# Kernel optimization log

Hardware: AMD Instinct MI355X
Metric: run time of the kernel (lower is better)

Reference implementation:

```python
"""Hybrid bidirectional encoder layer (Hymba-style parallel head groups).

One combined input projection feeds two token mixers that read the same
pre-RMSNormed input:
  A) differential attention (4 heads, two softmax maps per head, learned lambda)
  B) windowed grouped-query attention (8 q heads / 2 kv heads, +-128 window,
     learned per-head sink logit), evaluated in banded 128-query blocks.
Both mixers use QK RMS-norm and a shared T5 relative-position bias table
(32 bidirectional log-spaced buckets, one column per attention head).
Their outputs are concatenated and sent through one output projection.
The channel mixer is a gated MLP with a centred depthwise conv (width 3)
on the gate branch before SiLU.

Inputs : x_prompt (BATCH, SEQ, D_MODEL), x_sample (DEC_BATCH, DEC_SEQ, D_MODEL)
Outputs: (y_prompt (BATCH, SEQ, D_MODEL), y_sample (DEC_BATCH, DEC_SEQ, D_MODEL))
"""
import math
import jax, jax.numpy as jnp
from jax import lax

D_MODEL = 1024
BATCH = 8
SEQ = 2048
DEPTH = 1
DEC_BATCH = 16
DEC_SEQ = 2048

HEAD_DIM = 64
DIFF_HEADS = 4
WIN_HEADS = 8
WIN_KV_HEADS = 2
WIN_GROUP = WIN_HEADS // WIN_KV_HEADS
WINDOW = 128
BLOCK = 128
N_BUCKETS = 32
MAX_DISTANCE = 128
N_BIAS_HEADS = DIFF_HEADS + WIN_HEADS
D_FF = 2816
CONV_WIDTH = 3
EPS = 1e-6
NEG_INF = -1e30

DIFF_QK_W = DIFF_HEADS * 2 * HEAD_DIM
DIFF_V_W = DIFF_HEADS * 2 * HEAD_DIM
WIN_Q_W = WIN_HEADS * HEAD_DIM
WIN_KV_W = WIN_KV_HEADS * HEAD_DIM
D_IN = 2 * DIFF_QK_W + DIFF_V_W + WIN_Q_W + 2 * WIN_KV_W
D_MIX = DIFF_V_W + WIN_Q_W
SPLIT_POINTS = (DIFF_QK_W, 2 * DIFF_QK_W, 2 * DIFF_QK_W + DIFF_V_W,
                2 * DIFF_QK_W + DIFF_V_W + WIN_Q_W,
                2 * DIFF_QK_W + DIFF_V_W + WIN_Q_W + WIN_KV_W)


def rms_norm(x, g):
    xf = x.astype(jnp.float32)
    y = xf * lax.rsqrt(jnp.mean(xf * xf, axis=-1, keepdims=True) + EPS)
    return (y * g.astype(jnp.float32)).astype(x.dtype)


def rel_bucket(rel):
    """T5 bidirectional relative-position bucket; rel = key_pos - query_pos."""
    nb = N_BUCKETS // 2
    max_exact = nb // 2
    ret = jnp.where(rel > 0, nb, 0)
    n = jnp.abs(rel)
    nf = jnp.maximum(n, 1).astype(jnp.float32)
    large = max_exact + (jnp.log(nf / max_exact) / math.log(MAX_DISTANCE / max_exact)
                         * (nb - max_exact)).astype(jnp.int32)
    large = jnp.minimum(large, nb - 1)
    return ret + jnp.where(n < max_exact, n, large)


def diff_attention(q, k, v, bias_table, lam):
    """q,k: (B,S,H,2,D) normed; v: (B,S,H,2D). Dense bidirectional, swept in query blocks."""
    B, S = q.shape[0], q.shape[1]
    nb = S // BLOCK
    scale = HEAD_DIM ** -0.5
    table = bias_table[:, :DIFF_HEADS]
    kpos = jnp.arange(S)
    qb = q.reshape(B, nb, BLOCK, DIFF_HEADS, 2, HEAD_DIM).transpose(1, 0, 2, 3, 4, 5)
    lam32 = lam.astype(jnp.float32)

    def one_block(args):
        n, qblk = args
        qpos = n * BLOCK + jnp.arange(BLOCK)
        bias = table[rel_bucket(kpos[None, :] - qpos[:, None])]
        s = jnp.einsum('bqhmd,bkhmd->bhmqk', qblk, k).astype(jnp.float32) * scale
        s = s + bias.transpose(2, 0, 1)[None, :, None].astype(jnp.float32)
        p = jax.nn.softmax(s, axis=-1)
        a = p[:, :, 0] - lam32 * p[:, :, 1]
        return jnp.einsum('bhqk,bkhe->bqhe', a.astype(v.dtype), v)

    out = lax.map(one_block, (jnp.arange(nb), qb))
    return out.transpose(1, 0, 2, 3, 4).reshape(B, S, DIFF_HEADS, 2 * HEAD_DIM)


def window_attention(q, k, v, bias_table, sink):
    """q: (B,S,HQ,D); k,v: (B,S,HKV,D). Banded blocks, +-WINDOW, sink logit per head."""
    B, S = q.shape[0], q.shape[1]
    nb = S // BLOCK
    scale = HEAD_DIM ** -0.5
    qb = q.reshape(B, nb, BLOCK, WIN_KV_HEADS, WIN_GROUP, HEAD_DIM)

    def band(t):
        tp = jnp.pad(t, ((0, 0), (BLOCK, BLOCK), (0, 0), (0, 0)))
        tp = tp.reshape(B, nb + 2, BLOCK, WIN_KV_HEADS, HEAD_DIM)
        return jnp.concatenate([tp[:, :-2], tp[:, 1:-1], tp[:, 2:]], axis=2)

    kb, vb = band(k), band(v)
    qi = jnp.arange(BLOCK)
    kj = jnp.arange(3 * BLOCK) - BLOCK
    rel = kj[None, :] - qi[:, None]
    bias = bias_table[rel_bucket(rel)][..., DIFF_HEADS:]
    bias = bias.transpose(2, 0, 1).reshape(WIN_KV_HEADS, WIN_GROUP, BLOCK, 3 * BLOCK)
    kpos = jnp.arange(nb)[:, None] * BLOCK + kj[None, :]
    valid = ((jnp.abs(rel) <= WINDOW)[None]
             & (kpos >= 0)[:, None, :] & (kpos < S)[:, None, :])
    s = jnp.einsum('bnqhgd,bnkhd->bnhgqk', qb, kb).astype(jnp.float32) * scale
    s = s + bias[None, None].astype(jnp.float32)
    s = jnp.where(valid[None, :, None, None], s, NEG_INF)
    sink_col = jnp.broadcast_to(
        sink.astype(jnp.float32).reshape(1, 1, WIN_KV_HEADS, WIN_GROUP, 1, 1),
        s.shape[:-1] + (1,))
    p = jax.nn.softmax(jnp.concatenate([s, sink_col], axis=-1), axis=-1)[..., :-1]
    out = jnp.einsum('bnhgqk,bnkhd->bnqhgd', p.astype(v.dtype), vb)
    return out.reshape(B, S, WIN_HEADS * HEAD_DIM)


def dwconv_centered(u, w, b):
    """Depthwise conv over positions, width CONV_WIDTH, centred, zero padded. u: (B,S,C)."""
    S = u.shape[1]
    pad = CONV_WIDTH // 2
    up = jnp.pad(u, ((0, 0), (pad, pad), (0, 0)))
    return sum(up[:, i:i + S] * w[i] for i in range(CONV_WIDTH)) + b


def encoder_layer(x, layer_idx, norm_attn_g, w_in, diff_q_norm_g, diff_k_norm_g,
                  diff_lambda_q1, diff_lambda_k1, diff_lambda_q2, diff_lambda_k2,
                  diff_subln_g, win_q_norm_g, win_k_norm_g, win_sink, rel_bias,
                  w_out, norm_ffn_g, w_gate, w_up, conv_w, conv_b, w_down):
    B, S = x.shape[0], x.shape[1]
    h = rms_norm(x, norm_attn_g)
    proj = h @ w_in
    dq, dk, dv, wq, wk, wv = jnp.split(proj, SPLIT_POINTS, axis=-1)

    dq = rms_norm(dq.reshape(B, S, DIFF_HEADS, 2, HEAD_DIM), diff_q_norm_g)
    dk = rms_norm(dk.reshape(B, S, DIFF_HEADS, 2, HEAD_DIM), diff_k_norm_g)
    dv = dv.reshape(B, S, DIFF_HEADS, 2 * HEAD_DIM)
    lam_init = 0.8 - 0.6 * math.exp(-0.3 * layer_idx)
    lam = (jnp.exp(jnp.sum(diff_lambda_q1.astype(jnp.float32) * diff_lambda_k1.astype(jnp.float32)))
           - jnp.exp(jnp.sum(diff_lambda_q2.astype(jnp.float32) * diff_lambda_k2.astype(jnp.float32)))
           + lam_init)
    o_a = diff_attention(dq, dk, dv, rel_bias, lam)
    o_a = (rms_norm(o_a, diff_subln_g) * (1.0 - lam_init)).reshape(B, S, DIFF_V_W)

    wq = rms_norm(wq.reshape(B, S, WIN_HEADS, HEAD_DIM), win_q_norm_g)
    wk = rms_norm(wk.reshape(B, S, WIN_KV_HEADS, HEAD_DIM), win_k_norm_g)
    wv = wv.reshape(B, S, WIN_KV_HEADS, HEAD_DIM)
    o_b = window_attention(wq, wk, wv, rel_bias, win_sink)

    x = x + jnp.concatenate([o_a, o_b], axis=-1) @ w_out

    h = rms_norm(x, norm_ffn_g)
    u = dwconv_centered(h @ w_gate, conv_w, conv_b)
    x = x + (jax.nn.silu(u) * (h @ w_up)) @ w_down
    return x


def setup_inputs(seed: int = 0) -> dict:
    key = jax.random.key(seed)
    ks = jax.random.split(key, 22)
    f32 = jnp.float32

    def nrm(k, shape, scale):
        return jax.random.normal(k, shape, f32) * scale

    def gain(k, shape):
        return 1.0 + 0.05 * jax.random.normal(k, shape, f32)

    return {
        'x_prompt': nrm(ks[0], (BATCH, SEQ, D_MODEL), 1.0),
        'x_sample': nrm(ks[1], (DEC_BATCH, DEC_SEQ, D_MODEL), 1.0),
        'norm_attn_g': gain(ks[2], (DEPTH, D_MODEL)),
        'w_in': nrm(ks[3], (DEPTH, D_MODEL, D_IN), D_MODEL ** -0.5),
        'diff_q_norm_g': gain(ks[4], (DEPTH, HEAD_DIM)),
        'diff_k_norm_g': gain(ks[5], (DEPTH, HEAD_DIM)),
        'diff_lambda_q1': nrm(ks[6], (DEPTH, HEAD_DIM), 0.1),
        'diff_lambda_k1': nrm(ks[7], (DEPTH, HEAD_DIM), 0.1),
        'diff_lambda_q2': nrm(ks[8], (DEPTH, HEAD_DIM), 0.1),
        'diff_lambda_k2': nrm(ks[9], (DEPTH, HEAD_DIM), 0.1),
        'diff_subln_g': gain(ks[10], (DEPTH, 2 * HEAD_DIM)),
        'win_q_norm_g': gain(ks[11], (DEPTH, HEAD_DIM)),
        'win_k_norm_g': gain(ks[12], (DEPTH, HEAD_DIM)),
        'win_sink': nrm(ks[13], (DEPTH, WIN_HEADS), 0.5),
        'rel_bias': nrm(ks[14], (N_BUCKETS, N_BIAS_HEADS), 0.5),
        'w_out': nrm(ks[15], (DEPTH, D_MIX, D_MODEL), D_MIX ** -0.5),
        'norm_ffn_g': gain(ks[16], (DEPTH, D_MODEL)),
        'w_gate': nrm(ks[17], (DEPTH, D_MODEL, D_FF), D_MODEL ** -0.5),
        'w_up': nrm(ks[18], (DEPTH, D_MODEL, D_FF), D_MODEL ** -0.5),
        'conv_w': nrm(ks[19], (DEPTH, CONV_WIDTH, D_FF), CONV_WIDTH ** -0.5),
        'conv_b': nrm(ks[20], (DEPTH, D_FF), 0.02),
        'w_down': nrm(ks[21], (DEPTH, D_FF, D_MODEL), D_FF ** -0.5),
    }


def reference(x_prompt, x_sample, norm_attn_g, w_in, diff_q_norm_g, diff_k_norm_g,
              diff_lambda_q1, diff_lambda_k1, diff_lambda_q2, diff_lambda_k2,
              diff_subln_g, win_q_norm_g, win_k_norm_g, win_sink, rel_bias,
              w_out, norm_ffn_g, w_gate, w_up, conv_w, conv_b, w_down):
    def run(x):
        for l in range(DEPTH):
            x = encoder_layer(
                x, l, norm_attn_g[l], w_in[l], diff_q_norm_g[l], diff_k_norm_g[l],
                diff_lambda_q1[l], diff_lambda_k1[l], diff_lambda_q2[l], diff_lambda_k2[l],
                diff_subln_g[l], win_q_norm_g[l], win_k_norm_g[l], win_sink[l], rel_bias,
                w_out[l], norm_ffn_g[l], w_gate[l], w_up[l], conv_w[l], conv_b[l], w_down[l])
        return x

    y_prompt = run(x_prompt)
    y_sample = run(x_sample)
    return (y_prompt, y_sample)
```

## Files before the change

kernel.hip:

```cpp
#include <hip/hip_runtime.h>
#include <hip/hip_bf16.h>
#include <cstdio>
#include <cstdint>

#ifndef MK_N_LAUNCHES
#define MK_N_LAUNCHES 1
#endif

#define LAS __attribute__((address_space(3)))
#define GAS __attribute__((address_space(1)))
typedef unsigned short bf16_t;
typedef short bf16x8 __attribute__((ext_vector_type(8)));
typedef short s16x4 __attribute__((ext_vector_type(4)));
typedef float f32x2 __attribute__((ext_vector_type(2)));
typedef float f32x4 __attribute__((ext_vector_type(4)));
typedef float f32x16 __attribute__((ext_vector_type(16)));
typedef unsigned u32x2 __attribute__((ext_vector_type(2)));
typedef unsigned u32x4 __attribute__((ext_vector_type(4)));
typedef __bf16 bf16x2_t __attribute__((ext_vector_type(2)));

constexpr int DM = 1024, SEQ = 2048, NSEQ = 24, NTOK = NSEQ * SEQ, TOK_P = 8 * SEQ;
constexpr int DIN = 2304, DFF = 2816;
constexpr int C_DQ = 0, C_DK = 512, C_DV = 1024, C_WQ = 1536, C_WK = 2048, C_WV = 2176;
constexpr int NBH = 12;
constexpr float EPS = 1e-6f, LOG2E = 1.4426950408889634f, QSCALE = 0.125f * LOG2E;
constexpr float LAM_INIT = 0.2f;
constexpr int NWAVES = 8;

__device__ __forceinline__ unsigned cvtpk(float lo, float hi) { f32x2 v = {lo, hi}; bf16x2_t b = __builtin_convertvector(v, bf16x2_t); return __builtin_bit_cast(unsigned, b); }
__device__ __forceinline__ u32x4 pack8(f32x4 a, f32x4 b) { u32x4 w; w.x = cvtpk(a[0], a[1]); w.y = cvtpk(a[2], a[3]); w.z = cvtpk(b[0], b[1]); w.w = cvtpk(b[2], b[3]); return w; }
__device__ __forceinline__ float dot4(f32x4 a) { return (a[0] * a[0] + a[1] * a[1]) + (a[2] * a[2] + a[3] * a[3]); }

__device__ __forceinline__ unsigned q4(float a, float b, float c, float d) {
    const unsigned ua = __float_as_uint(a + 12582912.0f), ub = __float_as_uint(b + 12582912.0f), uc = __float_as_uint(c + 12582912.0f), ud = __float_as_uint(d + 12582912.0f);
    return (ua & 0xffu) | ((ub & 0xffu) << 8) | ((uc & 0xffu) << 16) | (ud << 24);
}
__device__ __forceinline__ unsigned f8x4(float a, float b, float c, float d) {
    int w = 0;
    w = __builtin_amdgcn_cvt_pk_fp8_f32(__builtin_amdgcn_fmed3f(a, -448.f, 448.f), __builtin_amdgcn_fmed3f(b, -448.f, 448.f), w, false);
    w = __builtin_amdgcn_cvt_pk_fp8_f32(__builtin_amdgcn_fmed3f(c, -448.f, 448.f), __builtin_amdgcn_fmed3f(d, -448.f, 448.f), w, true);
    return (unsigned)w;
}
constexpr float ACT8_SCALE = 8.0f, W8_TOP = 224.0f;
namespace pg8 {
constexpr int BM = 256, BK = 64, HALF = 128, HTB = HALF * BK * 2, STAGE_BYTES = 8 * HTB, NXCD = 8, WGM = 8;
__host__ __device__ __forceinline__ int lds_byte(int r, int c) { const int st = (r >> 4) * 2 + (c >> 5), rr = r & 15, cc = c & 31, ob = rr * 64 + cc * 2; return st * 1024 + (ob ^ (((ob >> 9) & 1) << 5)); }
__host__ __device__ __forceinline__ void stage_rc(int b, int& R, int& C) { const int st = b / 1024, sb = b % 1024, swz = sb ^ (((sb >> 9) & 1) << 5); R = (st >> 1) * 16 + swz / 64; C = (st & 1) * 32 + (swz % 64) / 2; }
__host__ __device__ __forceinline__ int perm32(int rho) { const int n = rho >> 4, i = rho & 15; return 8 * (i >> 2) + 4 * n + (i & 3); }

typedef int v4i32_t __attribute__((ext_vector_type(4)));
struct Unit { int pm, pn; };
struct Gemm { const bf16_t* A; const bf16_t* Bt; int K; int arows; };

struct StaticOrder {
    int nM, nN, nwg, G, c, rev;
    __device__ void init(int nM_, int nN_, int G_, int c_, int rev_ = 0) { nM = nM_; nN = nN_; nwg = nM * nN; G = G_; c = c_; rev = rev_; }
    __device__ bool next(int i, Unit& u) const {
        const int nr = (nwg - c + G - 1) / G; if (i >= nr) return false;
        const long L = (long)(rev ? nr - 1 - i : i) * G + c;
        int wgid = (int)L; { const int q = nwg / NXCD, r = nwg % NXCD, xcd = wgid % NXCD, off = wgid / NXCD; wgid = (xcd < r ? xcd * (q + 1) : r * (q + 1) + (xcd - r) * q) + off; }
        const int nig = WGM * nN, gid = wgid / nig, fm = gid * WGM, gsz = (nM - fm) < WGM ? (nM - fm) : WGM;
        u.pm = fm + ((wgid % nig) % gsz); u.pn = (wgid % nig) / gsz; return true;
    }
};


struct EpiProj {
    static constexpr bool PERM = true;
    bf16_t* P; const LAS float* gl; const float* fx; const float* swm;
    __device__ __forceinline__ void pre(const Unit& u, int wid, int lane_) const {
        int lane = lane_; asm volatile("" : "+v"(lane));
        if (wid >= 4) __builtin_amdgcn_global_load_lds((const unsigned*)(fx + u.pm * BM + 64 * (wid - 4) + lane), (LAS unsigned*)((LAS char*)gl + 1024 + (wid - 4) * 256), 4, 0, 0);
        if (wid == 2) __builtin_amdgcn_global_load_lds((const unsigned*)(swm + u.pn * 256 + lane * 4), (LAS unsigned*)((LAS char*)gl + 2048), 16, 0, 0);
    }
    __device__ __forceinline__ void operator()(const f32x4 (&acc)[2][2][4][2], const Unit& u, int wr, int wc, int fr, int fq, int lane) const {
        int fql = fq; asm volatile("" : "+v"(fql));
        f32x4 csw[2][2];
#pragma unroll
        for (int bj = 0; bj < 2; ++bj)
#pragma unroll
            for (int n = 0; n < 2; ++n) csw[bj][n] = *(const LAS f32x4*)(gl + 512 + 128 * bj + 32 * wc + 8 * fql + 4 * n) * (1.0f / 127.0f);
        const int gidx = u.pn * 4 + wc;
        int gsel = -1; float sc = 1.f;
        if (gidx < 8) { gsel = 0; sc = QSCALE; } else if (gidx < 16) { gsel = 1; } else if (gidx < 24) { } else if (gidx < 32) { gsel = 2; sc = QSCALE; } else if (gidx < 34) { gsel = 3; }
        const bool nrm = gsel >= 0; const LAS float* gain = gl + (nrm ? gsel : 0) * 64;
        f32x4 gv[2][2];
#pragma unroll
        for (int bj = 0; bj < 2; ++bj)
#pragma unroll
            for (int n = 0; n < 2; ++n) gv[bj][n] = nrm ? *(const LAS f32x4*)(gain + 32 * bj + 8 * fq + 4 * n) * sc : (f32x4){1.f, 1.f, 1.f, 1.f};
        bf16_t* base = P + (size_t)(u.pm * BM + wr * 64 + fr) * DIN + gidx * 64 + 8 * fq;
#pragma unroll
        for (int ai = 0; ai < 2; ++ai)
#pragma unroll
            for (int m = 0; m < 4; ++m) {
                const float fxr = gl[256 + ai * HALF + wr * 64 + m * 16 + fr];
                f32x4 v00 = __builtin_convertvector(__builtin_bit_cast(v4i32_t, acc[ai][0][m][0]), f32x4) * (csw[0][0] * fxr), v01 = __builtin_convertvector(__builtin_bit_cast(v4i32_t, acc[ai][0][m][1]), f32x4) * (csw[0][1] * fxr);
                f32x4 v10 = __builtin_convertvector(__builtin_bit_cast(v4i32_t, acc[ai][1][m][0]), f32x4) * (csw[1][0] * fxr), v11 = __builtin_convertvector(__builtin_bit_cast(v4i32_t, acc[ai][1][m][1]), f32x4) * (csw[1][1] * fxr);
                float rn = 1.f;
                if (nrm) { float ss = (dot4(v00) + dot4(v01)) + (dot4(v10) + dot4(v11)); ss += __shfl_xor(ss, 16); ss += __shfl_xor(ss, 32); rn = __builtin_amdgcn_rsqf(ss * (1.0f / 64.0f) + EPS); }
                v00 = v00 * rn * gv[0][0]; v01 = v01 * rn * gv[0][1]; v10 = v10 * rn * gv[1][0]; v11 = v11 * rn * gv[1][1];
                bf16_t* rowp = base + (size_t)(ai * HALF + m * 16) * DIN;
                const u32x4 pa = pack8(v00, v01), pb = pack8(v10, v11);
                u32x4 px; px.x = (unsigned)__builtin_amdgcn_mov_dpp((int)pb.x, 0x128, 0xf, 0xf, true); px.y = (unsigned)__builtin_amdgcn_mov_dpp((int)pb.y, 0x128, 0xf, 0xf, true);
                px.z = (unsigned)__builtin_amdgcn_mov_dpp((int)pb.z, 0x128, 0xf, 0xf, true); px.w = (unsigned)__builtin_amdgcn_mov_dpp((int)pb.w, 0x128, 0xf, 0xf, true);
                const bool hi8 = (fr & 8) != 0;
                bf16_t* r1p = base + (size_t)(ai * HALF + m * 16 - (hi8 ? 8 : 0)) * DIN + (hi8 ? 32 : 0);
                bf16_t* r2p = base + (size_t)(ai * HALF + m * 16 + (hi8 ? 0 : 8)) * DIN + (hi8 ? 0 : 32);
                *(u32x4*)(r1p) = hi8 ? px : pa; *(u32x4*)(r2p) = hi8 ? pa : px;
            }
    }
};

struct EpiOut {
    static constexpr bool PERM = true;
    const signed char* xq0; const float* __restrict__ sx0; float* __restrict__ sx1; LAS float* xl;
    signed char* x1q; float* fa; float* xs; unsigned* cnt;
    __device__ __forceinline__ void pre(const Unit&, int, int) const {}
    __device__ __forceinline__ void operator()(f32x4 (&acc)[2][2][4][2], const Unit& u, int wr, int wc, int fr, int fq, int lane) const {
        asm volatile("" : "+v"(fr), "+v"(fq));
        const int rowbase = u.pm * BM;
        const int col0 = u.pn * BM + wc * 64 + 8 * fq;
#pragma unroll
        for (int ai = 0; ai < 2; ++ai) {
            u32x2 xv[4][2]; float s0[4];
#pragma unroll
            for (int m = 0; m < 4; ++m) { const size_t row = (size_t)(rowbase + ai * HALF + wr * 64 + m * 16 + fr); const signed char* xr = xq0 + row * DM + col0;
                s0[m] = sx0[row];
#pragma unroll
                for (int bj = 0; bj < 2; ++bj) xv[m][bj] = *(const u32x2*)(xr + bj * 32); }
#pragma unroll
            for (int m = 0; m < 4; ++m) {
                const int rl = ai * HALF + wr * 64 + m * 16 + fr; float s = 0.f, am = 0.f;
#pragma unroll
                for (int bj = 0; bj < 2; ++bj) {
                    const int wx = (int)xv[m][bj].x, wy = (int)xv[m][bj].y; f32x4 x0, x1;
                    x0[0] = (float)((wx << 24) >> 24); x0[1] = (float)((wx << 16) >> 24); x0[2] = (float)((wx << 8) >> 24); x0[3] = (float)(wx >> 24);
                    x1[0] = (float)((wy << 24) >> 24); x1[1] = (float)((wy << 16) >> 24); x1[2] = (float)((wy << 8) >> 24); x1[3] = (float)(wy >> 24);
                    const f32x4 o0 = x0 * s0[m] + acc[ai][bj][m][0], o1 = x1 * s0[m] + acc[ai][bj][m][1];
                    acc[ai][bj][m][0] = o0; acc[ai][bj][m][1] = o1;
#pragma unroll
                    for (int i = 0; i < 4; ++i) am = __builtin_fmaxf(am, __builtin_fmaxf(__builtin_fabsf(o0[i]), __builtin_fabsf(o1[i])));
                    s += dot4(o0) + dot4(o1); }
                s += __shfl_xor(s, 16); s += __shfl_xor(s, 32);
                am = __builtin_fmaxf(am, __shfl_xor(am, 16)); am = __builtin_fmaxf(am, __shfl_xor(am, 32));
                if (fq == 0) { xl[rl * 8 + wc] = s; xl[rl * 8 + 4 + wc] = am; }
            }
        }
        asm volatile("s_waitcnt lgkmcnt(0)" ::: "memory"); __builtin_amdgcn_s_barrier(); asm volatile("" ::: "memory");
        const int t = (wr * 4 + wc) * 64 + lane;
        if (t < 256) {
            const f32x4 q = *(const LAS f32x4*)(xl + t * 8), a4 = *(const LAS f32x4*)(xl + t * 8 + 4);
            float* sl = xs + ((size_t)(rowbase + t) * 4 + u.pn) * 2;
            __hip_atomic_store(sl, (q[0] + q[1]) + (q[2] + q[3]), __ATOMIC_RELAXED, __HIP_MEMORY_SCOPE_AGENT);
            __hip_atomic_store(sl + 1, __builtin_fmaxf(__builtin_fmaxf(a4[0], a4[1]), __builtin_fmaxf(a4[2], a4[3])), __ATOMIC_RELAXED, __HIP_MEMORY_SCOPE_AGENT);
            asm volatile("s_waitcnt vmcnt(0)" ::: "memory");
            if (lane == 0) (void)__hip_atomic_fetch_add(cnt + u.pm, 1u, __ATOMIC_RELAXED, __HIP_MEMORY_SCOPE_AGENT);
        }
        if (t < 64) {
            unsigned sp = 0; while (__builtin_amdgcn_readfirstlane(__hip_atomic_load(cnt + u.pm, __ATOMIC_RELAXED, __HIP_MEMORY_SCOPE_AGENT)) < 16u) { __builtin_amdgcn_s_sleep(1); if (++sp > (1u << 22)) break; }
        }
        asm volatile("s_waitcnt lgkmcnt(0)" ::: "memory"); __builtin_amdgcn_s_barrier(); asm volatile("" ::: "memory");
        if (t < 256) {
            const float* sl = xs + (size_t)(rowbase + t) * 8; float ss = 0.f, am = 0.f;
#pragma unroll
            for (int j = 0; j < 4; ++j) { ss += __hip_atomic_load(sl + 2 * j, __ATOMIC_RELAXED, __HIP_MEMORY_SCOPE_AGENT); am = __builtin_fmaxf(am, __hip_atomic_load(sl + 2 * j + 1, __ATOMIC_RELAXED, __HIP_MEMORY_SCOPE_AGENT)); }
            xl[2048 + t] = am > 0.f ? 127.0f / am : 0.f;
            if (u.pn == 0) { fa[rowbase + t] = __builtin_amdgcn_rsqf(ss * (1.0f / DM) + EPS) * am * (1.0f / 127.0f); sx1[rowbase + t] = am * (1.0f / 127.0f); }
        }
        asm volatile("s_waitcnt lgkmcnt(0)" ::: "memory"); __builtin_amdgcn_s_barrier(); asm volatile("" ::: "memory");
#pragma unroll
        for (int ai = 0; ai < 2; ++ai)
#pragma unroll
            for (int m = 0; m < 4; ++m) { const int rl = ai * HALF + wr * 64 + m * 16 + fr; const float inv = xl[2048 + rl];
                signed char* qp = x1q + (size_t)(rowbase + rl) * DM + col0;
#pragma unroll
                for (int bj = 0; bj < 2; ++bj) { const f32x4 b0 = acc[ai][bj][m][0] * inv, b1 = acc[ai][bj][m][1] * inv;
                    u32x2 o; o.x = q4(b0[0], b0[1], b0[2], b0[3]); o.y = q4(b1[0], b1[1], b1[2], b1[3]);
                    *(u32x2*)(qp + 32 * bj) = o; } }
    }
};

__device__ __forceinline__ float dpp8(float x) { return __builtin_bit_cast(float, __builtin_amdgcn_mov_dpp(__builtin_bit_cast(int, x), 0x128, 0xf, 0xf, true)); }
struct EpiDown {
    static constexpr bool PERM = true;
    const signed char* __restrict__ x1q; const float* __restrict__ sx1; float* __restrict__ out; const float* __restrict__ wmx;
    __device__ __forceinline__ void pre(const Unit&, int, int) const {}
    __device__ __forceinline__ void operator()(const f32x4 (&acc)[2][2][4][2], const Unit& u, int wr, int wc, int fr, int fq, int lane) const {
        asm volatile("" : "+v"(fr), "+v"(fq));
        const int col0 = u.pn * BM + wc * 32 + 8 * fq; const bool hi8 = (fr & 8) != 0;
        f32x4 cs[2][2];
#pragma unroll
        for (int bj = 0; bj < 2; ++bj)
#pragma unroll
            for (int n = 0; n < 2; ++n) cs[bj][n] = *(const f32x4*)(wmx + col0 + bj * HALF + 4 * n) * (1.0f / (W8_TOP * ACT8_SCALE));
#pragma unroll
        for (int ai = 0; ai < 2; ++ai) {
            u32x2 w[4][2]; float sx[4];
#pragma unroll
            for (int m = 0; m < 4; ++m) { const size_t row = (size_t)(u.pm * BM + ai * HALF + wr * 64 + m * 16 + fr); const size_t off = row * DM + col0;
                sx[m] = sx1[row];
#pragma unroll
                for (int bj = 0; bj < 2; ++bj) w[m][bj] = *(const u32x2*)(x1q + off + bj * HALF); }
#pragma unroll
            for (int m = 0; m < 4; ++m) { const size_t off = (size_t)(u.pm * BM + ai * HALF + wr * 64 + m * 16 + fr) * DM + col0;
#pragma unroll
                for (int bj = 0; bj < 2; ++bj) { const int wx = (int)w[m][bj].x, wy = (int)w[m][bj].y;
                    f32x4 r0, r1;
                    r0[0] = (float)((wx << 24) >> 24) * sx[m]; r0[1] = (float)((wx << 16) >> 24) * sx[m]; r0[2] = (float)((wx << 8) >> 24) * sx[m]; r0[3] = (float)(wx >> 24) * sx[m];
                    r1[0] = (float)((wy << 24) >> 24) * sx[m]; r1[1] = (float)((wy << 16) >> 24) * sx[m]; r1[2] = (float)((wy << 8) >> 24) * sx[m]; r1[3] = (float)(wy >> 24) * sx[m];
                    const f32x4 q0 = r0 + acc[ai][bj][m][0] * cs[bj][0], q1 = r1 + acc[ai][bj][m][1] * cs[bj][1];
                    f32x4 qx; qx[0] = dpp8(q1[0]); qx[1] = dpp8(q1[1]); qx[2] = dpp8(q1[2]); qx[3] = dpp8(q1[3]);
                    const long d1 = hi8 ? (long)(4 - 8 * DM) : 0, d2 = hi8 ? 0 : (long)(4 + 8 * DM);
                    __builtin_nontemporal_store(hi8 ? qx : q0, (f32x4*)(out + off + bj * HALF + d1)); __builtin_nontemporal_store(hi8 ? q0 : qx, (f32x4*)(out + off + bj * HALF + d2)); } } }
    }
};

template <int CTRL> __device__ __forceinline__ float dppz(float x) { return __builtin_bit_cast(float, __builtin_amdgcn_update_dpp(0, __builtin_bit_cast(int, x), CTRL, 0xf, 0xf, true)); }
struct EpiFfn {
    static constexpr bool PERM = true;
    unsigned char* act; const float* fa; const float* swm; const float* cw; const float* cb; LAS float* xl;
    __device__ __forceinline__ void pre(const Unit& u, int wid, int lane_) const {
        int lane = lane_; asm volatile("" : "+v"(lane));
        const int tok0 = 254 * u.pm - 1;
        if (wid >= 4) { int tok = tok0 + 64 * (wid - 4) + lane; tok = tok < 0 ? 0 : (tok > NTOK - 1 ? NTOK - 1 : tok);
            __builtin_amdgcn_global_load_lds((const unsigned*)(fa + tok), (LAS unsigned*)((LAS char*)xl + 4096 + (wid - 4) * 256), 4, 0, 0); }
        if (wid == 2) __builtin_amdgcn_global_load_lds((const unsigned*)(swm + u.pn * 256 + lane * 4), (LAS unsigned*)((LAS char*)xl + 5120), 16, 0, 0);
        if (wid < 2) { const float* src = (wid == 0 ? (lane < 32 ? cw : cw + DFF) : (lane < 32 ? cw + 2 * DFF : cb)) + u.pn * 128 + (lane & 31) * 4;
            __builtin_amdgcn_global_load_lds((const unsigned*)src, (LAS unsigned*)((LAS char*)xl + 20480 + wid * 1024), 16, 0, 0); }
    }
    template <int AI, int M, bool MASK>
    __device__ __forceinline__ void conv_rows(const f32x4 (&acc)[2][2][4][2], const f32x4 (&w0)[2], const f32x4 (&w1)[2], const f32x4 (&w2)[2], const f32x4 (&bb)[2],
                                              int tok, int rl, int G, int xc, int fr, int ch0) const {
        const bool pcut = MASK && (tok & (SEQ - 1)) == 0, ncut = MASK && (tok & (SEQ - 1)) == SEQ - 1;
        f32x4 r0, r1;
#pragma unroll
        for (int n = 0; n < 2; ++n) { f32x4 res;
            f32x4 ex = (f32x4){0.f, 0.f, 0.f, 0.f};
            if (M == 0) { if (G > 0) ex = *(const LAS f32x4*)(xl + (2 * (G - 1) + 1) * 128 + xc + 4 * n); ex = fr == 0 ? ex : (f32x4){0.f, 0.f, 0.f, 0.f}; }
            if (M == 3) { if (G < 3) ex = *(const LAS f32x4*)(xl + (2 * (G + 1)) * 128 + xc + 4 * n); ex = fr == 15 ? ex : (f32x4){0.f, 0.f, 0.f, 0.f}; }
#pragma unroll
            for (int i = 0; i < 4; ++i) {
                const float own = acc[AI][0][M][n][i];
                float pr = dppz<0x111>(own);
                pr += (M > 0) ? dppz<0x10F>(acc[AI][0][M > 0 ? M - 1 : 0][n][i]) : ex[i];
                float nx = dppz<0x101>(own);
                nx += (M < 3) ? dppz<0x11F>(acc[AI][0][M < 3 ? M + 1 : 3][n][i]) : ex[i];
                if (MASK) { pr = pcut ? 0.f : pr; nx = ncut ? 0.f : nx; }
                const float uc = fmaf(w0[n][i], pr, fmaf(w1[n][i], own, fmaf(w2[n][i], nx, bb[n][i])));
                const float sg = uc * __builtin_amdgcn_rcpf(1.0f + __builtin_amdgcn_exp2f(-LOG2E * uc));
                res[i] = sg * acc[AI][1][M][n][i] * ACT8_SCALE;
            }
            if (n == 0) r0 = res; else r1 = res; }
        if (rl != 0 && rl != 255 && tok < NTOK) { u32x2 o; o.x = f8x4(r0[0], r0[1], r0[2], r0[3]); o.y = f8x4(r1[0], r1[1], r1[2], r1[3]); *(u32x2*)(act + (size_t)tok * DFF + ch0) = o; }
    }
    __device__ __forceinline__ void operator()(f32x4 (&acc)[2][2][4][2], const Unit& u, int wr, int wc, int fr, int fq, int lane) const {
        const int ch0 = u.pn * 128 + wc * 32 + 8 * fq;
        const int tok0 = 254 * u.pm - 1;
        int fql = fq; asm volatile("" : "+v"(fql));
        const int xc = wc * 32 + 8 * fql;
        f32x4 su[2];
#pragma unroll
        for (int n = 0; n < 2; ++n) su[n] = *(const LAS f32x4*)(xl + 1280 + 128 + xc + 4 * n) * (1.0f / 127.0f);
#pragma unroll
        for (int ai = 0; ai < 2; ++ai)
#pragma unroll
            for (int m = 0; m < 4; ++m) { const float rs = xl[1024 + ai * HALF + wr * 64 + m * 16 + fr];
#pragma unroll
                for (int n = 0; n < 2; ++n) { const f32x4 rsu = su[n] * rs;
                    acc[ai][0][m][n] = __builtin_convertvector(__builtin_bit_cast(v4i32_t, acc[ai][0][m][n]), f32x4) * rs;
                    acc[ai][1][m][n] = __builtin_convertvector(__builtin_bit_cast(v4i32_t, acc[ai][1][m][n]), f32x4) * rsu; } }
#pragma unroll
        for (int ai = 0; ai < 2; ++ai) { const int G = 2 * ai + wr;
            if (fr == 0) { *(LAS f32x4*)(xl + (2 * G) * 128 + xc) = acc[ai][0][0][0]; *(LAS f32x4*)(xl + (2 * G) * 128 + xc + 4) = acc[ai][0][0][1]; }
            if (fr == 15) { *(LAS f32x4*)(xl + (2 * G + 1) * 128 + xc) = acc[ai][0][3][0]; *(LAS f32x4*)(xl + (2 * G + 1) * 128 + xc + 4) = acc[ai][0][3][1]; } }
        asm volatile("s_waitcnt lgkmcnt(0)" ::: "memory"); __builtin_amdgcn_s_barrier(); asm volatile("" ::: "memory"); __builtin_amdgcn_sched_barrier(0);
        f32x4 w0[2], w1[2], w2[2], bb[2];
#pragma unroll
        for (int n = 0; n < 2; ++n) { const LAS float* wl = xl + 5120 + xc + 4 * n; const f32x4 sgc = *(const LAS f32x4*)(xl + 1280 + xc + 4 * n) * (1.0f / 127.0f);
            w0[n] = *(const LAS f32x4*)(wl) * sgc; w1[n] = *(const LAS f32x4*)(wl + 128) * sgc; w2[n] = *(const LAS f32x4*)(wl + 256) * sgc; bb[n] = *(const LAS f32x4*)(wl + 384); }
#define FFN_ROWS(AI, M) do { const int tb_ = tok0 + AI * HALF + wr * 64 + M * 16; const int G_ = 2 * AI + wr; \
        conv_rows<AI, M, true>(acc, w0, w1, w2, bb, tb_ + fr, AI * HALF + wr * 64 + M * 16 + fr, G_, xc, fr, ch0); \
        if ((M) & 1) __builtin_amdgcn_sched_barrier(0); } while (0)
        FFN_ROWS(0, 0); FFN_ROWS(0, 1); FFN_ROWS(0, 2); FFN_ROWS(0, 3); FFN_ROWS(1, 0); FFN_ROWS(1, 1); FFN_ROWS(1, 2); FFN_ROWS(1, 3);
#undef FFN_ROWS
    }
};

typedef int v8i32_t __attribute__((ext_vector_type(8)));
template <class Epi, class Sched, bool ALIGN_EPI = true, bool SP2 = true, int QM = 0>
__device__ __forceinline__ void gemm_phase(LAS unsigned char* lds, const Gemm g, const Sched& S, const Epi& E) {
    const int tid = threadIdx.x, wid = __builtin_amdgcn_readfirstlane(tid >> 6), lane = tid & 63, wr = wid >> 2, wc = wid & 3, fr = lane & 15, fq = lane >> 4;
    const int K = g.K, nt = K / BK;
    unsigned voffA[2], voffB[2];
#pragma unroll
    for (int i = 0; i < 2; ++i) { int R, C; stage_rc(tid * 16 + i * 8192, R, C); const int Rb = Epi::PERM ? ((R & ~31) + perm32(R & 31)) : R;
        voffA[i] = (unsigned)(R * K + C) * 2u; voffB[i] = (unsigned)(Rb * K + C) * 2u; }
    const size_t kstep = (size_t)(BK * 2);
    const size_t hstep = (size_t)HALF * K * 2;
    const size_t tstepB = 2 * hstep;
    const size_t tstepA = (size_t)g.arows * K * 2;
    const unsigned ldsw = (unsigned)wid * 1024u;
    const int aoff = lds_byte(wr * 64 + fr, fq * 8), boff = lds_byte(wc * 32 + fr, fq * 8);
#define PG8_SA(b, h) (((b) * 2 + (h)) * HTB)
#define PG8_SB(b, h) ((4 + (b) * 2 + (h)) * HTB)
#define PG8_STAGE(bufoff, gbase, voff) do { _Pragma("unroll") for (int _i = 0; _i < 2; ++_i) \
        __builtin_amdgcn_global_load_lds((const unsigned*)((const char*)(gbase) + (voff)[_i]), (LAS unsigned*)(lds + (bufoff) + ldsw + _i * 8192), 16, 0, 0); } while (0)
#define PG8_LDA(dst, b, h) do { _Pragma("unroll") for (int m = 0; m < 4; ++m) _Pragma("unroll") for (int k = 0; k < 2; ++k) dst[m][k] = *(const LAS bf16x8*)(lds + PG8_SA(b, h) + aoff + m * 2048 + k * 1024); } while (0)
#define PG8_LDB(dst, b, h) do { _Pragma("unroll") for (int n = 0; n < 2; ++n) _Pragma("unroll") for (int k = 0; k < 2; ++k) dst[n][k] = *(const LAS bf16x8*)(lds + PG8_SB(b, h) + boff + n * 2048 + k * 1024); } while (0)
#define PG8_MMA(ai, bj, At, Bt) do { __builtin_amdgcn_s_setprio(1); \
    if constexpr (QM == 2) { _Pragma("unroll") for (int m = 0; m < 4; ++m) _Pragma("unroll") for (int n = 0; n < 2; ++n) { \
        const v8i32_t b8_ = __builtin_shufflevector(__builtin_bit_cast(v4i32_t, Bt[n][0]), __builtin_bit_cast(v4i32_t, Bt[n][1]), 0, 1, 2, 3, 4, 5, 6, 7), a8_ = __builtin_shufflevector(__builtin_bit_cast(v4i32_t, At[m][0]), __builtin_bit_cast(v4i32_t, At[m][1]), 0, 1, 2, 3, 4, 5, 6, 7); \
        asm volatile("v_mfma_scale_f32_16x16x128_f8f6f4 %0, %1, %2, %0, %3, %3 op_sel_hi:[0,0,0]" : "+v"(acc[ai][bj][m][n]) : "v"(b8_), "v"(a8_), "v"(one8)); } } \
    else _Pragma("unroll") for (int m = 0; m < 4; ++m) _Pragma("unroll") for (int n = 0; n < 2; ++n) _Pragma("unroll") for (int k = 0; k < 2; ++k) \
        { if constexpr (QM == 1) acc[ai][bj][m][n] = __builtin_bit_cast(f32x4, __builtin_amdgcn_mfma_i32_16x16x64_i8(__builtin_bit_cast(v4i32_t, Bt[n][k]), __builtin_bit_cast(v4i32_t, At[m][k]), __builtin_bit_cast(v4i32_t, acc[ai][bj][m][n]), 0, 0, 0)); \
          else acc[ai][bj][m][n] = __builtin_amdgcn_mfma_f32_16x16x32_bf16(Bt[n][k], At[m][k], acc[ai][bj][m][n], 0, 0, 0); } __builtin_amdgcn_s_setprio(0); } while (0)
#define PG8_WAIT_V(n) asm volatile("s_waitcnt vmcnt(" #n ")" ::: "memory")
#define PG8_WAIT_L(n) asm volatile("s_waitcnt lgkmcnt(" #n ")" ::: "memory")
#define PG8_BAR __builtin_amdgcn_s_barrier()
#define PG8_SCHED __builtin_amdgcn_sched_barrier(0)
    Unit cur, nxt; int ui = 0;
    if (!S.next(0, cur)) return;
    const int one8 = 0x7f7f7f7f;
    f32x4 acc[2][2][4][2];
#pragma unroll
    for (int a = 0; a < 2; ++a)
#pragma unroll
        for (int b = 0; b < 2; ++b)
#pragma unroll
            for (int m = 0; m < 4; ++m)
#pragma unroll
                for (int n = 0; n < 2; ++n) acc[a][b][m][n] = (f32x4){0.f, 0.f, 0.f, 0.f};
    bf16x8 At[4][2], B0[2][2], B1[2][2];
    const char* cA = (const char*)g.A + (size_t)cur.pm * tstepA; const char* cB = (const char*)g.Bt + (size_t)cur.pn * tstepB;
    if constexpr (SP2) {
        PG8_STAGE(PG8_SB(0, 0), cB, voffB); PG8_STAGE(PG8_SB(0, 1), cB + hstep, voffB); PG8_STAGE(PG8_SA(0, 0), cA, voffA); PG8_STAGE(PG8_SA(0, 1), cA + hstep, voffA);
        if (wr == 1) PG8_BAR;
        PG8_WAIT_V(2); PG8_BAR;
        PG8_STAGE(PG8_SB(1, 0), cB + kstep, voffB); PG8_STAGE(PG8_SA(1, 0), cA + kstep, voffA); PG8_STAGE(PG8_SB(1, 1), cB + hstep + kstep, voffB);
        PG8_WAIT_V(6); PG8_BAR;
    } else {
        PG8_STAGE(PG8_SB(0, 0), cB, voffB); PG8_STAGE(PG8_SA(0, 0), cA, voffA); PG8_STAGE(PG8_SB(0, 1), cB + hstep, voffB); PG8_STAGE(PG8_SA(0, 1), cA + hstep, voffA);
        if (wr == 1) PG8_BAR;
        PG8_WAIT_V(4); PG8_BAR;
        PG8_STAGE(PG8_SB(1, 0), cB + kstep, voffB); PG8_STAGE(PG8_SA(1, 0), cA + kstep, voffA); PG8_STAGE(PG8_SB(1, 1), cB + hstep + kstep, voffB);
        PG8_WAIT_V(6); PG8_BAR;
    }
    for (;;) {
        const bool has_next = S.next(ui + 1, nxt);
        const char* nA = has_next ? (const char*)g.A + (size_t)nxt.pm * tstepA : cA; const char* nB = has_next ? (const char*)g.Bt + (size_t)nxt.pn * tstepB : cB;
        for (int t = 0; t < nt; t += 2) {
            const bool last = (t == nt - 2);
            const char* a1 = cA + (size_t)(t + 1) * kstep;
            const char* a2 = last ? nA : cA + (size_t)(t + 2) * kstep; const char* b2 = last ? nB : cB + (size_t)(t + 2) * kstep;
            const char* a3 = a2 + kstep; const char* b3 = b2 + kstep;
            if (last) E.pre(cur, wid, lane);
            if constexpr (SP2) {
            PG8_LDB(B0, 0, 0); PG8_LDB(B1, 0, 1); PG8_SCHED; PG8_LDA(At, 0, 0); PG8_STAGE(PG8_SA(1, 1), a1 + hstep, voffA);
            PG8_WAIT_V(8); PG8_WAIT_L(0); PG8_BAR; PG8_MMA(0, 0, At, B0); PG8_MMA(0, 1, At, B1); PG8_BAR; PG8_SCHED;
            PG8_LDA(At, 0, 1); PG8_STAGE(PG8_SB(0, 0), b2, voffB); PG8_STAGE(PG8_SB(0, 1), b2 + hstep, voffB); PG8_STAGE(PG8_SA(0, 0), a2, voffA);
            PG8_WAIT_V(8); PG8_WAIT_L(0); PG8_BAR; PG8_MMA(1, 0, At, B0); PG8_MMA(1, 1, At, B1); PG8_BAR; PG8_SCHED;
            PG8_LDB(B0, 1, 0); PG8_LDB(B1, 1, 1); PG8_SCHED; PG8_LDA(At, 1, 0); PG8_STAGE(PG8_SA(0, 1), a2 + hstep, voffA);
            PG8_WAIT_V(8); PG8_WAIT_L(0); PG8_BAR; PG8_MMA(0, 0, At, B0); PG8_MMA(0, 1, At, B1); PG8_BAR; PG8_SCHED;
            PG8_LDA(At, 1, 1); PG8_STAGE(PG8_SB(1, 0), b3, voffB); PG8_STAGE(PG8_SB(1, 1), b3 + hstep, voffB); PG8_STAGE(PG8_SA(1, 0), a3, voffA);
            PG8_WAIT_V(8); PG8_WAIT_L(0); PG8_BAR; PG8_MMA(1, 0, At, B0); PG8_MMA(1, 1, At, B1); PG8_BAR; PG8_SCHED;
            } else {
            PG8_LDB(B0, 0, 0); PG8_SCHED; PG8_LDA(At, 0, 0); PG8_STAGE(PG8_SA(1, 1), a1 + hstep, voffA);
            PG8_WAIT_L(8); PG8_BAR; PG8_WAIT_L(0); PG8_MMA(0, 0, At, B0); PG8_BAR; PG8_SCHED;
            PG8_LDB(B1, 0, 1); PG8_STAGE(PG8_SB(0, 0), b2, voffB);
            PG8_BAR; PG8_WAIT_L(0); PG8_MMA(0, 1, At, B1); PG8_BAR;
            PG8_LDA(At, 0, 1); PG8_STAGE(PG8_SA(0, 0), a2, voffA);
            PG8_BAR; PG8_WAIT_L(0); PG8_MMA(1, 0, At, B0); PG8_BAR; PG8_SCHED;
            PG8_STAGE(PG8_SB(0, 1), b2 + hstep, voffB);
            PG8_WAIT_V(6); PG8_BAR; PG8_MMA(1, 1, At, B1); PG8_BAR;
            PG8_LDB(B0, 1, 0); PG8_SCHED; PG8_LDA(At, 1, 0); PG8_STAGE(PG8_SA(0, 1), a2 + hstep, voffA);
            PG8_WAIT_L(8); PG8_BAR; PG8_WAIT_L(0); PG8_MMA(0, 0, At, B0); PG8_BAR; PG8_SCHED;
            PG8_LDB(B1, 1, 1); PG8_STAGE(PG8_SB(1, 0), b3, voffB);
            PG8_BAR; PG8_WAIT_L(0); PG8_MMA(0, 1, At, B1); PG8_BAR;
            PG8_LDA(At, 1, 1); PG8_STAGE(PG8_SA(1, 0), a3, voffA);
            PG8_BAR; PG8_WAIT_L(0); PG8_MMA(1, 0, At, B0); PG8_BAR; PG8_SCHED;
            PG8_STAGE(PG8_SB(1, 1), b3 + hstep, voffB);
            PG8_WAIT_V(6); PG8_BAR; PG8_MMA(1, 1, At, B1); PG8_BAR;
            }
        }
        if constexpr (ALIGN_EPI) { if (wr == 0) PG8_BAR; }
        E(acc, cur, wr, wc, fr, fq, lane);
        if (!has_next) break;
#pragma unroll
        for (int a = 0; a < 2; ++a)
#pragma unroll
            for (int b = 0; b < 2; ++b)
#pragma unroll
                for (int m = 0; m < 4; ++m)
#pragma unroll
                    for (int n = 0; n < 2; ++n) acc[a][b][m][n] = (f32x4){0.f, 0.f, 0.f, 0.f};
        cur = nxt; cA = nA; cB = nB; ++ui;
        if constexpr (ALIGN_EPI) { if (wr == 1) PG8_BAR; }
    }
    PG8_WAIT_V(0);
    if constexpr (!ALIGN_EPI) { if (wr == 0) PG8_BAR; }
    PG8_BAR;
#undef PG8_SA
#undef PG8_SB
#undef PG8_STAGE
#undef PG8_LDA
#undef PG8_LDB
#undef PG8_MMA
#undef PG8_WAIT_V
#undef PG8_WAIT_L
#undef PG8_BAR
#undef PG8_SCHED
}
}

namespace att {
constexpr int PITCH = DIN;
#define SBAR() __builtin_amdgcn_sched_barrier(0)
#define KSW(row, colB) ((row) * 128 + ((colB) ^ ((((row) >> 1) & 7) << 4)))
__device__ __forceinline__ int crow(int r, int hi) { return (r & 3) + 8 * (r >> 2) + 4 * hi; }
__device__ __forceinline__ int rel_bucket(int rel) {
    const int n = rel < 0 ? -rel : rel; int v;
    if (n < 8) v = n; else { v = 2 + (31 - __clz(n * n)); v = v > 15 ? 15 : v; }
    return (rel > 0 ? 16 : 0) + v;
}
constexpr float THR = 5.0f;

__device__ __forceinline__ void partialSM(f32x16& p0, f32x16& p1, float off, float& m_reg, float& alpha) {
    float pmax = p0[0];
#pragma unroll
    for (int r = 1; r < 16; ++r) pmax = fmaxf(pmax, p0[r]);
#pragma unroll
    for (int r = 0; r < 16; ++r) pmax = fmaxf(pmax, p1[r]);
    { auto rr = __builtin_amdgcn_permlane32_swap(__float_as_uint(pmax), __float_as_uint(pmax), false, false);
      pmax = fmaxf(__uint_as_float(rr[0]), __uint_as_float(rr[1])); }
    pmax += off;
    if (__builtin_expect(__all(pmax - m_reg <= THR), 1)) { alpha = 1.f; }
    else { const float mn = fmaxf(m_reg, pmax); alpha = __builtin_amdgcn_exp2f(m_reg - mn); m_reg = mn; }
    const float sub = off - m_reg;
#pragma unroll
    for (int r = 0; r < 16; ++r) { p0[r] += sub; p1[r] += sub; }
#pragma unroll
    for (int r = 0; r < 16; ++r) p0[r] = __builtin_amdgcn_exp2f(p0[r]);
}
__device__ __forceinline__ void finishSM(f32x16& p0, f32x16& p1, float alpha, float& l_reg, bf16x8& pa0, bf16x8& pa1, bf16x8& pa2, bf16x8& pa3) {
#pragma unroll
    for (int r = 0; r < 16; ++r) p1[r] = __builtin_amdgcn_exp2f(p1[r]);
    float ps = 0;
#pragma unroll
    for (int r = 0; r < 16; ++r) ps += p0[r];
#pragma unroll
    for (int r = 0; r < 16; ++r) ps += p1[r];
    { auto rr = __builtin_amdgcn_permlane32_swap(__float_as_uint(ps), __float_as_uint(ps), false, false);
      ps = __uint_as_float(rr[0]) + __uint_as_float(rr[1]); }
    l_reg = l_reg * alpha + ps;
#define PK4(P, BASE, OUT) do { unsigned a0 = cvtpk(P[BASE + 0], P[BASE + 1]), a1 = cvtpk(P[BASE + 2], P[BASE + 3]);   \
    unsigned b0 = cvtpk(P[BASE + 4], P[BASE + 5]), b1 = cvtpk(P[BASE + 6], P[BASE + 7]);                              \
    auto r0 = __builtin_amdgcn_permlane32_swap(a0, b0, false, false); auto r1 = __builtin_amdgcn_permlane32_swap(a1, b1, false, false); \
    u32x4 w = {r0[0], r1[0], r0[1], r1[1]}; OUT = __builtin_bit_cast(bf16x8, w); } while (0)
    PK4(p0, 0, pa0); PK4(p0, 8, pa1); PK4(p1, 0, pa2); PK4(p1, 8, pa3);
#undef PK4
}
__device__ __forceinline__ void qkt64(f32x16& p0, f32x16& p1, const LAS char* Ks, const bf16x8* qr, int r32, int hi) {
#pragma unroll
    for (int d0 = 0; d0 < 4; ++d0) { const int cb = (d0 * 16 + hi * 8) * 2;
        const bf16x8 b0 = *(const LAS bf16x8*)(Ks + KSW(r32, cb));
        const bf16x8 b1 = *(const LAS bf16x8*)(Ks + KSW(r32, cb) + 4096);
        p0 = __builtin_amdgcn_mfma_f32_32x32x16_bf16(b0, qr[d0], p0, 0, 0, 0); p1 = __builtin_amdgcn_mfma_f32_32x32x16_bf16(b1, qr[d0], p1, 0, 0, 0); }
}
template <int NCB> __device__ __forceinline__ int v_st(int k, int c) { const int kk = (k & ~0xC) | ((k & 4) << 1) | ((k & 8) >> 1); return ((kk >> 3) * NCB + (c >> 5)) * 512 + ((kk & 7) * 32 + (c & 31)) * 2; }
__device__ __forceinline__ int v_rd_base(int lane) { return ((lane & 3) << 3) | (((lane >> 2) & 3) << 6) | (((lane >> 4) & 1) << 5) | (((lane >> 5) & 1) << 8); }
template <int NCB> constexpr int v_rd_off(int d0, int ks, int half) { return d0 * 512 + ks * (NCB * 1024) + half * (NCB * 512); }
template <int OFF> __device__ __forceinline__ s16x4 tr_read(int vb) { s16x4 r; asm volatile("ds_read_b64_tr_b16 %0, %1 offset:%2" : "=&v"(r) : "v"(vb), "i"(OFF) : "memory"); return r; }
template <int NCB, int D0> __device__ __forceinline__ void pv_one(f32x16& od, int vb, bf16x8 pa0, bf16x8 pa1, bf16x8 pa2, bf16x8 pa3) {
    const s16x4 l0 = tr_read<v_rd_off<NCB>(D0, 0, 0)>(vb), h0 = tr_read<v_rd_off<NCB>(D0, 0, 1)>(vb), l1 = tr_read<v_rd_off<NCB>(D0, 1, 0)>(vb), h1 = tr_read<v_rd_off<NCB>(D0, 1, 1)>(vb);
    const s16x4 l2 = tr_read<v_rd_off<NCB>(D0, 2, 0)>(vb), h2 = tr_read<v_rd_off<NCB>(D0, 2, 1)>(vb), l3 = tr_read<v_rd_off<NCB>(D0, 3, 0)>(vb), h3 = tr_read<v_rd_off<NCB>(D0, 3, 1)>(vb);
    asm volatile("s_waitcnt lgkmcnt(0)" ::: "memory"); SBAR();
#define PK(L, H) (bf16x8){L[0], L[1], L[2], L[3], H[0], H[1], H[2], H[3]}
    od = __builtin_amdgcn_mfma_f32_32x32x16_bf16(pa0, PK(l0, h0), od, 0, 0, 0);
    od = __builtin_amdgcn_mfma_f32_32x32x16_bf16(pa1, PK(l1, h1), od, 0, 0, 0);
    od = __builtin_amdgcn_mfma_f32_32x32x16_bf16(pa2, PK(l2, h2), od, 0, 0, 0);
    od = __builtin_amdgcn_mfma_f32_32x32x16_bf16(pa3, PK(l3, h3), od, 0, 0, 0);
#undef PK
}

constexpr int D_V = 0, D_K = 49152, D_WS = 81920, D_TB = 83968, D_ST = 86016, D_END = D_ST + 65536;
constexpr int NT = SEQ / 64;

typedef short v4i16_t __attribute__((ext_vector_type(4)));
__device__ __forceinline__ s16x4 vtr(const LAS char* p) { return __builtin_bit_cast(s16x4, __builtin_amdgcn_ds_read_tr16_b64_v4i16((LAS v4i16_t*)p)); }
#define PIN(x) asm volatile("" : "+v"(x))
#define MX3(a, b, c) __builtin_fmaxf(__builtin_fmaxf((a), (b)), (c))
#define EX(v) __builtin_amdgcn_exp2f(v)
#define MFMA32(a, b, c) __builtin_amdgcn_mfma_f32_32x32x16_bf16((a), (b), (c), 0, 0, 0)
constexpr float THRL = 6.0f;
__device__ __forceinline__ float rowmax32(const f32x16& C0, const f32x16& C1) {
    float a = MX3(C0[0], C0[1], C1[0]), b = MX3(C0[2], C0[3], C1[1]); a = MX3(a, C1[2], C1[3]);
#pragma unroll
    for (int r = 4; r < 16; r += 4) { a = MX3(a, C0[r], C0[r + 1]); b = MX3(b, C0[r + 2], C0[r + 3]); a = MX3(a, C1[r], C1[r + 1]); b = MX3(b, C1[r + 2], C1[r + 3]); }
    float rm = __builtin_fmaxf(a, b);
    auto rr = __builtin_amdgcn_permlane32_swap(__float_as_uint(rm), __float_as_uint(rm), false, false);
    return __builtin_fmaxf(__uint_as_float(rr[0]), __uint_as_float(rr[1]));
}
__device__ __forceinline__ void diff_pass(f32x16 (&o)[4], float& l_out, const bf16_t* Qw, const bf16_t* __restrict__ Kh, const bf16_t* __restrict__ Vh,
                                          LAS char* lds, int qa, float cL, float cR) {
    const int tid = threadIdx.x, wid = __builtin_amdgcn_readfirstlane(tid >> 6), lane = tid & 63, r32 = lane & 31, hi = lane >> 5;
    LAS char* V_lds = lds + D_V; LAS char* K_lds = lds + D_K;
    LAS float* wsf = (LAS float*)(lds + D_WS) + wid * 64 + 32;
    const LAS float* tb = (const LAS float*)(lds + D_TB);
#pragma unroll
    for (int d = 0; d < 4; ++d) o[d] = f32x16{};
    bf16x8 qr[4];
#pragma unroll
    for (int d0 = 0; d0 < 4; ++d0) qr[d0] = *(const bf16x8*)(Qw + d0 * 16);
#pragma unroll
    for (int d0 = 0; d0 < 4; ++d0) PIN(qr[d0]);
    const bf16_t* ksrc; const bf16_t* vsrc0;
    { const int row = wid * 8 + (lane >> 3), pos = lane & 7;
      ksrc = Kh + (long)row * PITCH + ((pos ^ ((row >> 1) & 7)) * 8);
      vsrc0 = Vh + (long)row * PITCH + ((pos ^ (((row >> 1) & 1) << 2)) * 8); }
    const LAS char* kq[4];
    { const int sw = (r32 >> 1) & 7;
#pragma unroll
      for (int d0 = 0; d0 < 4; ++d0) kq[d0] = K_lds + r32 * 128 + (((2 * d0 + hi) ^ sw) << 4); }
    const LAS char* vpe; const LAS char* vpo;
    { const int q = (lane & 15) >> 2, p = lane & 3, g = (lane >> 4) & 1, sw = (q >> 1) & 1;
      vpe = V_lds + (4 * hi + q) * 128 + sw * 64 + g * 32 + p * 8; vpo = V_lds + (4 * hi + q) * 128 + (sw ^ 1) * 64 + g * 32 + p * 8; }
#define DMA_K(j, ko) __builtin_amdgcn_global_load_lds((const unsigned*)(ksrc + (long)(j) * 64 * PITCH), (LAS unsigned*)(K_lds + (ko) + wid * 1024), 16, 0, 0)
#define DMA_V(j, vo) do { __builtin_amdgcn_global_load_lds((const unsigned*)(vsrc0 + (long)(j) * 64 * PITCH), (LAS unsigned*)(V_lds + (vo) + wid * 1024), 16, 0, 0); \
    __builtin_amdgcn_global_load_lds((const unsigned*)(vsrc0 + 64 + (long)(j) * 64 * PITCH), (LAS unsigned*)(V_lds + (vo) + 8192 + wid * 1024), 16, 0, 0); } while (0)
#define WAIT_BAR(N) do { asm volatile("s_waitcnt vmcnt(" #N ") lgkmcnt(0)" ::: "memory"); __builtin_amdgcn_s_barrier(); asm volatile("" ::: "memory"); } while (0)
    float mhat, l_reg = 0.f; bool resc = false;
    f32x16 pA0, pA1, pB0, pB1;
    bf16x8 kf[4]; s16x4 vlo[6], vhi[6]; u32x4 pw0, pw1, pw2, pw3;
#define KRD(i, KS) do { kf[(i) & 3] = *(const LAS bf16x8*)(kq[(i) >> 1] + (KS) + ((i) & 1) * 4096); } while (0)
    WAIT_BAR(0);
    DMA_K(0, 0); DMA_K(1, 8192); DMA_V(0, 0); DMA_K(2, 16384); DMA_K(3, 24576); DMA_V(1, 16384);
    WAIT_BAR(7);
    {
        float off0 = 0.f; const int d_ = -qa;
        if (d_ <= -154) { pA0 = f32x16{}; pA1 = f32x16{}; off0 = cL; }
        else { const LAS float* t_ = tb + (d_ + 256 + 4 * hi - r32);
#pragma unroll
            for (int r = 0; r < 16; ++r) { pA0[r] = t_[(r & 3) + 8 * (r >> 2)]; pA1[r] = t_[32 + (r & 3) + 8 * (r >> 2)]; } }
#pragma unroll
        for (int d0 = 0; d0 < 4; ++d0) { const bf16x8 k0_ = *(const LAS bf16x8*)(kq[d0]), k1_ = *(const LAS bf16x8*)(kq[d0] + 4096);
            pA0 = MFMA32(k0_, qr[d0], pA0); pA1 = MFMA32(k1_, qr[d0], pA1); }
        const float rm = rowmax32(pA0, pA1);
        mhat = rm + off0;
#pragma unroll
        for (int r = 0; r < 16; ++r) { pA0[r] = EX(pA0[r] - rm); pA1[r] = EX(pA1[r] - rm); }
    }
    WAIT_BAR(3);
    KRD(0, 8192); KRD(1, 8192); KRD(2, 8192); KRD(3, 8192);
#define PKW(P, B) cvtpk(P[B], P[(B) + 1])
#define PAF(k) __builtin_bit_cast(bf16x8, pw##k)
#define VFR(i) (bf16x8){vlo[(i) % 6][0], vlo[(i) % 6][1], vlo[(i) % 6][2], vlo[(i) % 6][3], vhi[(i) % 6][0], vhi[(i) % 6][1], vhi[(i) % 6][2], vhi[(i) % 6][3]}
#define VRD(i, VS) do { const LAS char* vq_ = ((((i) & 3) & 1) ? vpo : vpe) + (VS) + (((i) & 3) >> 1) * 8192 + ((i) >> 2) * 2048; vlo[(i) % 6] = vtr(vq_); vhi[(i) % 6] = vtr(vq_ + 1024); } while (0)
#define GAPA(g, CC, QI, KB, A0, A1, A2, A3, W0, W1, PW) do { CC = MFMA32(kf[(g) & 3], qr[QI], CC); if ((g) + 4 < 8) KRD((g) + 4, KB); sacc += A0; sacc += A1; sacc += A2; sacc += A3; PIN(sacc); W0; W1; PIN(PW); SBAR(); } while (0)
#define GAPB(i, X, B, VB, KN, PRE) do { o[(i) & 3] = MFMA32(PAF_SEL(i), VFR(i), o[(i) & 3]); X[B] = EX(X[B]); X[(B) + 1] = EX(X[(B) + 1]); PIN(X); if ((i) + 5 < 16) VRD((i) + 5, VB); \
    if ((PRE) && (i) >= 8 && (i) < 12) KRD((i) - 8, KN); SBAR(); } while (0)
#define PAF_SEL(i) (((i) >> 2) == 0 ? PAF(0) : ((i) >> 2) == 1 ? PAF(1) : ((i) >> 2) == 2 ? PAF(2) : PAF(3))
#define STEP(C0, C1, P0, P1, t, KB, VB, KN, PRE) do { SBAR(); \
    { const int d_ = (t) * 64 - qa; \
      if (d_ > -154 && d_ < 122) { const LAS float* t_ = tb + (d_ + 256 + 4 * hi - r32); \
        _Pragma("unroll") for (int r = 0; r < 16; ++r) { C0[r] = t_[(r & 3) + 8 * (r >> 2)] - mhat; C1[r] = t_[32 + (r & 3) + 8 * (r >> 2)] - mhat; } } \
      else { const float cs_ = (d_ < 0 ? cL : cR) - mhat; _Pragma("unroll") for (int r = 0; r < 16; ++r) { C0[r] = cs_; C1[r] = cs_; } } } \
    PIN(C0); PIN(C1); SBAR(); \
    float sacc = (P0[0] + P0[1]); \
    GAPA(0, C0, 0, KB, P0[2],  P0[3],  P0[4],  P0[5],  pw0[0] = PKW(P0, 0),  pw0[1] = PKW(P0, 2),  pw0); \
    GAPA(1, C1, 0, KB, P0[6],  P0[7],  P0[8],  P0[9],  pw0[2] = PKW(P0, 4),  pw0[3] = PKW(P0, 6),  pw0); \
    GAPA(2, C0, 1, KB, P0[10], P0[11], P0[12], P0[13], pw1[0] = PKW(P0, 8),  pw1[1] = PKW(P0, 10), pw1); \
    GAPA(3, C1, 1, KB, P0[14], P0[15], P1[0],  P1[1],  pw1[2] = PKW(P0, 12), pw1[3] = PKW(P0, 14), pw1); \
    GAPA(4, C0, 2, KB, P1[2],  P1[3],  P1[4],  P1[5],  pw2[0] = PKW(P1, 0),  pw2[1] = PKW(P1, 2),  pw2); \
    GAPA(5, C1, 2, KB, P1[6],  P1[7],  P1[8],  P1[9],  pw2[2] = PKW(P1, 4),  pw2[3] = PKW(P1, 6),  pw2); \
    GAPA(6, C0, 3, KB, P1[10], P1[11], P1[12], P1[13], pw3[0] = PKW(P1, 8),  pw3[1] = PKW(P1, 10), pw3); \
    GAPA(7, C1, 3, KB, P1[14], P1[15], 0.f,    0.f,    pw3[2] = PKW(P1, 12), pw3[3] = PKW(P1, 14), pw3); \
    l_reg += sacc; \
    VRD(0, VB); VRD(1, VB); VRD(2, VB); VRD(3, VB); VRD(4, VB); \
    { const float rm = rowmax32(C0, C1); resc = false; \
      if (__builtin_expect(__any(rm > THRL), 0)) { const float dl = __builtin_fmaxf(rm, 0.f); mhat += dl; \
        _Pragma("unroll") for (int r = 0; r < 16; ++r) { C0[r] -= dl; C1[r] -= dl; } \
        const float f = EX(-dl); l_reg *= f; if (hi == 0) wsf[r32] = f; resc = true; } } \
    SBAR(); \
    GAPB(0, C0, 0, VB, KN, PRE);  GAPB(1, C0, 2, VB, KN, PRE);  GAPB(2, C0, 4, VB, KN, PRE);   GAPB(3, C0, 6, VB, KN, PRE); \
    GAPB(4, C0, 8, VB, KN, PRE);  GAPB(5, C0, 10, VB, KN, PRE); GAPB(6, C0, 12, VB, KN, PRE);  GAPB(7, C0, 14, VB, KN, PRE); \
    GAPB(8, C1, 0, VB, KN, PRE);  GAPB(9, C1, 2, VB, KN, PRE);  GAPB(10, C1, 4, VB, KN, PRE);  GAPB(11, C1, 6, VB, KN, PRE); \
    GAPB(12, C1, 8, VB, KN, PRE); GAPB(13, C1, 10, VB, KN, PRE); GAPB(14, C1, 12, VB, KN, PRE); GAPB(15, C1, 14, VB, KN, PRE); \
    } while (0)
#define RESC() do { if (resc) { asm volatile("s_waitcnt lgkmcnt(0)" ::: "memory"); \
    _Pragma("unroll") for (int d = 0; d < 4; ++d) _Pragma("unroll") for (int r = 0; r < 16; ++r) o[d][r] *= wsf[crow(r, hi)]; } } while (0)
    int ks_cur = 8192, ks_n1 = 16384, ks_n3 = 0;
    int vs_prev = 0, vs_next = 32768;
#define ROT() do { ks_cur = (ks_cur + 8192) & 24576; ks_n1 = (ks_n1 + 8192) & 24576; ks_n3 = (ks_n3 + 8192) & 24576; vs_prev = vs_prev == 32768 ? 0 : vs_prev + 16384; vs_next = vs_next == 32768 ? 0 : vs_next + 16384; } while (0)
#define STEPX(C0, C1, P0, P1, t, PRE) STEP(C0, C1, P0, P1, t, ks_cur, vs_prev, ks_n1, PRE)
#pragma unroll 1
    for (int t = 1; t + 4 < NT; t += 2) {
        DMA_K(t + 3, ks_n3); DMA_V(t + 1, vs_next);
        STEPX(pB0, pB1, pA0, pA1, t, true);
        WAIT_BAR(3); RESC(); ROT();
        DMA_K(t + 4, ks_n3); DMA_V(t + 2, vs_next);
        STEPX(pA0, pA1, pB0, pB1, t + 1, true);
        WAIT_BAR(3); RESC(); ROT();
    }
    DMA_V(NT - 2, vs_next);
    STEPX(pB0, pB1, pA0, pA1, NT - 3, true);
    WAIT_BAR(2); RESC(); ROT();
    DMA_V(NT - 1, vs_next);
    STEPX(pA0, pA1, pB0, pB1, NT - 2, true);
    WAIT_BAR(2); RESC(); ROT();
    STEPX(pB0, pB1, pA0, pA1, NT - 1, false);
    WAIT_BAR(0); RESC(); ROT();
    { float sacc = 0.f;
#pragma unroll
      for (int r = 0; r < 16; ++r) sacc += pB0[r];
#pragma unroll
      for (int r = 0; r < 16; ++r) sacc += pB1[r];
      l_reg += sacc;
      pw0 = (u32x4){PKW(pB0, 0), PKW(pB0, 2), PKW(pB0, 4), PKW(pB0, 6)}; pw1 = (u32x4){PKW(pB0, 8), PKW(pB0, 10), PKW(pB0, 12), PKW(pB0, 14)};
      pw2 = (u32x4){PKW(pB1, 0), PKW(pB1, 2), PKW(pB1, 4), PKW(pB1, 6)}; pw3 = (u32x4){PKW(pB1, 8), PKW(pB1, 10), PKW(pB1, 12), PKW(pB1, 14)};
      SBAR();
#define DRAIN(i) do { VRD(i, vs_prev); o[(i) & 3] = MFMA32(PAF_SEL(i), VFR(i), o[(i) & 3]); } while (0)
      DRAIN(0); DRAIN(1); DRAIN(2); DRAIN(3); DRAIN(4); DRAIN(5); DRAIN(6); DRAIN(7); DRAIN(8); DRAIN(9); DRAIN(10); DRAIN(11); DRAIN(12); DRAIN(13); DRAIN(14); DRAIN(15);
#undef DRAIN
    }
    { auto rr = __builtin_amdgcn_permlane32_swap(__float_as_uint(l_reg), __float_as_uint(l_reg), false, false); l_out = __uint_as_float(rr[0]) + __uint_as_float(rr[1]); }
#undef DMA_K
#undef DMA_V
#undef WAIT_BAR
#undef ROT
#undef KRD
#undef PKW
#undef PAF
#undef VFR
#undef VRD
#undef GAPA
#undef GAPB
#undef PAF_SEL
#undef STEP
#undef STEPX
#undef RESC
}

__device__ __forceinline__ void diff_unit(int b, int h, int qb, const bf16_t* P, bf16_t* O, LAS char* lds, float lam, const float* relb) {
    const int tid = threadIdx.x, wid = __builtin_amdgcn_readfirstlane(tid >> 6), lane = tid & 63, r32 = lane & 31, hi = lane >> 5;
    const long rowbase = (long)b * SEQ; const int q0 = qb * 256, qa = q0 + wid * 32;
    LAS float* tb = (LAS float*)(lds + D_TB);
    LAS float* li_l = (LAS float*)(lds + D_WS) + wid * 64;
    tb[tid] = relb[rel_bucket(tid - 256) * NBH + h] * LOG2E;
    const float cL = relb[15 * NBH + h] * LOG2E, cR = relb[31 * NBH + h] * LOG2E;
    const bf16_t* Qrow = P + (rowbase + qa + r32) * PITCH + C_DQ + h * 128 + hi * 8;
    const bf16_t* Kh = P + rowbase * PITCH + C_DK + h * 128;
    const bf16_t* Vh = P + rowbase * PITCH + C_DV + h * 128;
    LAS u32x4* stash = (LAS u32x4*)(lds + D_ST + wid * 8192);
    f32x16 o[4]; float l_reg;
#pragma unroll 1
    for (int pass = 0; pass < 2; ++pass) {
        const int mo = pass == 0 ? 64 : 0;
        diff_pass(o, l_reg, Qrow + mo, Kh + mo, Vh, lds, qa, cL, cR);
        int ln = lane; asm volatile("" : "+v"(ln));
        const int r32e = ln & 31, hie = ln >> 5;
        if (hie == 0) li_l[r32e] = l_reg; asm volatile("s_waitcnt lgkmcnt(0)" ::: "memory");
        if (pass == 0) {
            float rli[16];
#pragma unroll
            for (int r = 0; r < 16; ++r) rli[r] = -lam * __builtin_amdgcn_rcpf(li_l[crow(r, hie)]);
#pragma unroll
            for (int d0 = 0; d0 < 4; ++d0) {
                u32x4 w0, w1;
                w0.x = cvtpk(o[d0][0] * rli[0], o[d0][1] * rli[1]); w0.y = cvtpk(o[d0][2] * rli[2], o[d0][3] * rli[3]); w0.z = cvtpk(o[d0][4] * rli[4], o[d0][5] * rli[5]); w0.w = cvtpk(o[d0][6] * rli[6], o[d0][7] * rli[7]);
                w1.x = cvtpk(o[d0][8] * rli[8], o[d0][9] * rli[9]); w1.y = cvtpk(o[d0][10] * rli[10], o[d0][11] * rli[11]); w1.z = cvtpk(o[d0][12] * rli[12], o[d0][13] * rli[13]); w1.w = cvtpk(o[d0][14] * rli[14], o[d0][15] * rli[15]);
                stash[(2 * d0) * 64 + ln] = w0; stash[(2 * d0 + 1) * 64 + ln] = w1;
            }
        } else {
            float rli[16], ssq[16];
#pragma unroll
            for (int r = 0; r < 16; ++r) { rli[r] = __builtin_amdgcn_rcpf(li_l[crow(r, hie)]); ssq[r] = 0.f; }
#pragma unroll
            for (int d0 = 0; d0 < 4; ++d0) {
                const u32x4 w0 = stash[(2 * d0) * 64 + ln], w1 = stash[(2 * d0 + 1) * 64 + ln];
                const unsigned ww[8] = {w0.x, w0.y, w0.z, w0.w, w1.x, w1.y, w1.z, w1.w};
#pragma unroll
                for (int r = 0; r < 16; ++r) { const float c = __uint_as_float((r & 1) ? (ww[r >> 1] & 0xffff0000u) : (ww[r >> 1] << 16));
                    const float x = fmaf(o[d0][r], rli[r], c); o[d0][r] = x; ssq[r] = fmaf(x, x, ssq[r]); }
            }
            asm volatile("s_waitcnt lgkmcnt(0)" ::: "memory");
#pragma unroll
            for (int r = 0; r < 16; ++r) { float s = ssq[r];
                s += __shfl_xor(s, 1); s += __shfl_xor(s, 2); s += __shfl_xor(s, 4); s += __shfl_xor(s, 8); s += __shfl_xor(s, 16);
                ssq[r] = __builtin_amdgcn_rsqf(s * (1.0f / 128.0f) + EPS); }
            LAS bf16_t* stg = (LAS bf16_t*)(lds + D_ST + wid * 8192);
#pragma unroll
            for (int r = 0; r < 16; ++r) { const int orow = crow(r, hie);
#pragma unroll
                for (int d0 = 0; d0 < 4; ++d0) stg[orow * 128 + d0 * 32 + r32e] = (bf16_t)(cvtpk(o[d0][r] * ssq[r], 0.f) & 0xffffu); }
            asm volatile("s_waitcnt lgkmcnt(0)" ::: "memory");
            bf16_t* Ow = O + (rowbase + qa + (ln >> 4)) * DM + h * 128 + (ln & 15) * 8;
            const LAS bf16_t* sl = stg + (ln >> 4) * 128 + (ln & 15) * 8;
#pragma unroll
            for (int i = 0; i < 8; ++i) { const u32x4 v = *(const LAS u32x4*)(sl + i * 512); *(u32x4*)(Ow + (long)i * 4 * DM) = v; }
        }
    }
    asm volatile("s_waitcnt lgkmcnt(0)" ::: "memory"); __syncthreads();
}

constexpr int W_K = 0, W_V = 49152, W_TB = 98304, W_WS = 106496, W_OST = 108544, W_END = W_OST + 32768;
__device__ __forceinline__ void win_unit(int b, int kvh, int qb, const bf16_t* P, bf16_t* O, LAS char* lds, const float* relb, const float* sink) {
    const int tid = threadIdx.x, wid = __builtin_amdgcn_readfirstlane(tid >> 6), lane = tid & 63, r32 = lane & 31, hi = lane >> 5;
    const long rowbase = (long)b * SEQ; const int q0 = qb * 128, kbase = q0 - 128;
    LAS float* tbw = (LAS float*)(lds + W_TB);
#pragma unroll
    for (int e = 0; e < 4; ++e) { const int idx = tid + e * 512, g = idx >> 9, rel = (idx & 511) - 256;
        tbw[idx] = (rel >= -128 && rel <= 128) ? (relb[rel_bucket(rel) * NBH + 4 + 4 * kvh + g] - sink[4 * kvh + g]) * LOG2E : -1e30f; }
    { int tl = tid; asm volatile("" : "+v"(tl));
      const int kr = tl >> 3, kc = (tl & 7) * 8, kst = KSW(kr, kc * 2), vst = v_st<2>(kr, kc);
      const bf16_t* Kh = P + rowbase * PITCH + C_WK + kvh * 64; const bf16_t* Vh = P + rowbase * PITCH + C_WV + kvh * 64;
      bf16x8 kreg[6], vreg[6];
#pragma unroll
      for (int t = 0; t < 6; ++t) { const int k0 = kbase + 64 * t; if (k0 >= 0 && k0 < SEQ) { kreg[t] = *(const bf16x8*)(&Kh[(long)(k0 + kr) * PITCH + kc]); vreg[t] = *(const bf16x8*)(&Vh[(long)(k0 + kr) * PITCH + kc]); } }
#pragma unroll
      for (int t = 0; t < 6; ++t) { const int k0 = kbase + 64 * t; if (k0 >= 0 && k0 < SEQ) { *(LAS bf16x8*)(lds + W_K + t * 8192 + kst) = kreg[t]; *(LAS bf16x8*)(lds + W_V + t * 8192 + vst) = vreg[t]; } }
    }
    __syncthreads();
    const int g = wid >> 1, hq = 4 * kvh + g;
    LAS float* li_l = (LAS float*)(lds + W_WS) + wid * 64;
    const LAS float* tbg = tbw + g * 512;
    const int vbw = (int)(uintptr_t)(lds + W_V) + v_rd_base(lane);
#pragma unroll 1
    for (int jb = 0; jb < 2; ++jb) {
        const int ql = 64 * (wid & 1) + 32 * jb;
        const bf16_t* Qw = P + (rowbase + q0 + ql + r32) * PITCH + C_WQ + hq * 64 + hi * 8;
        bf16x8 qr[4];
#pragma unroll
        for (int d0 = 0; d0 < 4; ++d0) qr[d0] = *(const bf16x8*)(Qw + d0 * 16);
        float l_reg = 0.f;
        f32x16 o[2]; o[0] = f32x16{}; o[1] = f32x16{};
        const int t_lo = ql >> 6;
#pragma unroll 1
        for (int t = t_lo; t < t_lo + 5; ++t) {
            const int k0 = kbase + 64 * t; if (k0 < 0 || k0 >= SEQ) continue;
            const int d_ = 64 * t - 128 - ql;
            const LAS float* t_ = tbg + (d_ + 256 + 4 * hi - r32);
            f32x16 p0, p1;
#pragma unroll
            for (int r = 0; r < 16; ++r) { p0[r] = t_[(r & 3) + 8 * (r >> 2)]; p1[r] = t_[32 + (r & 3) + 8 * (r >> 2)]; }
            qkt64(p0, p1, lds + W_K + t * 8192, qr, r32, hi);
#pragma unroll
            for (int r = 0; r < 16; ++r) { p0[r] = __builtin_amdgcn_exp2f(p0[r]); p1[r] = __builtin_amdgcn_exp2f(p1[r]); }
            bf16x8 pa0, pa1, pa2, pa3;
            {
                float ps = 0;
#pragma unroll
                for (int r = 0; r < 16; ++r) ps += p0[r];
#pragma unroll
                for (int r = 0; r < 16; ++r) ps += p1[r];
                l_reg += ps;
#define PK4(Pv, BASE, OUT) do { unsigned a0 = cvtpk(Pv[BASE + 0], Pv[BASE + 1]), a1 = cvtpk(Pv[BASE + 2], Pv[BASE + 3]);   \
    unsigned b0 = cvtpk(Pv[BASE + 4], Pv[BASE + 5]), b1 = cvtpk(Pv[BASE + 6], Pv[BASE + 7]);                              \
    auto r0 = __builtin_amdgcn_permlane32_swap(a0, b0, false, false); auto r1 = __builtin_amdgcn_permlane32_swap(a1, b1, false, false); \
    u32x4 w = {r0[0], r1[0], r0[1], r1[1]}; OUT = __builtin_bit_cast(bf16x8, w); } while (0)
                PK4(p0, 0, pa0); PK4(p0, 8, pa1); PK4(p1, 0, pa2); PK4(p1, 8, pa3);
#undef PK4
            }
            const int vb = vbw + t * 8192;
            pv_one<2, 0>(o[0], vb, pa0, pa1, pa2, pa3); pv_one<2, 1>(o[1], vb, pa0, pa1, pa2, pa3);
        }
        { auto rr = __builtin_amdgcn_permlane32_swap(__float_as_uint(l_reg), __float_as_uint(l_reg), false, false); l_reg = 1.0f + __uint_as_float(rr[0]) + __uint_as_float(rr[1]); }
        int ln = lane; asm volatile("" : "+v"(ln));
        const int r32e = ln & 31, hie = ln >> 5;
        if (hie == 0) li_l[r32e] = l_reg; asm volatile("s_waitcnt lgkmcnt(0)" ::: "memory");
        float rli[16];
#pragma unroll
        for (int r = 0; r < 16; ++r) rli[r] = __builtin_amdgcn_rcpf(li_l[crow(r, hie)]);
        LAS bf16_t* stg = (LAS bf16_t*)(lds + W_OST + wid * 4096);
#pragma unroll
        for (int r = 0; r < 16; ++r) { const int orow = crow(r, hie);
#pragma unroll
            for (int d0 = 0; d0 < 2; ++d0) stg[orow * 64 + d0 * 32 + r32e] = (bf16_t)(cvtpk(o[d0][r] * rli[r], 0.f) & 0xffffu); }
        asm volatile("s_waitcnt lgkmcnt(0)" ::: "memory");
        bf16_t* Ow = O + (rowbase + q0 + ql + (ln >> 3)) * DM + 512 + hq * 64 + (ln & 7) * 8;
        const LAS bf16_t* sl = stg + (ln >> 3) * 64 + (ln & 7) * 8;
#pragma unroll
        for (int i = 0; i < 4; ++i) { const u32x4 v = *(const LAS u32x4*)(sl + i * 512); *(u32x4*)(Ow + (long)i * 8 * DM) = v; }
        asm volatile("s_waitcnt lgkmcnt(0)" ::: "memory");
    }
    asm volatile("s_waitcnt lgkmcnt(0)" ::: "memory"); __syncthreads();
}
#undef SBAR
#undef KSW
}

constexpr size_t MiB = 1u << 20;
constexpr size_t WS_CTL = 0, CTL_ZERO_BYTES = 64 * 1024;
constexpr size_t WS_W1 = 1 * MiB;
constexpr size_t WS_W2 = WS_W1 + (size_t)DIN * DM * 2;
constexpr size_t WS_W3 = WS_W2 + (size_t)DM * DM * 2;
constexpr size_t WS_W4 = WS_W3 + (size_t)2 * DFF * DM * 2;
constexpr size_t WS_XS = 24 * MiB;
constexpr int CW_WMAX4 = 5120;
constexpr int CW_GBAR = 6400;
constexpr int CW_P3CNT = 4480;
constexpr size_t WS_FA = 26 * MiB;
constexpr size_t WS_FX = 26 * MiB + 512 * 1024;
constexpr int CW_WMAX1 = 13824, CW_W1CNT = 16200;
constexpr int CW_WMAX = 8192;
constexpr size_t WS_X0S = 27 * MiB;
constexpr size_t WS_PROJ = 28 * MiB;
constexpr size_t WS_OB = 244 * MiB;
constexpr size_t WS_XQ = 340 * MiB;
constexpr size_t WS_X1Q = 340 * MiB;
constexpr size_t WS_X1B = 388 * MiB;
constexpr size_t WS_ACT = 28 * MiB;
constexpr size_t WS_END = WS_X1B + (size_t)NTOK * DM * 2;
static_assert(WS_W4 + (size_t)DM * DFF * 2 <= WS_XS && WS_XS + (size_t)NTOK * 32 <= WS_FA && WS_FA + (size_t)NTOK * 4 <= WS_FX && WS_FX + (size_t)NTOK * 4 <= WS_X0S && WS_X0S + (size_t)NTOK * 4 <= WS_PROJ, "d_ws map");
static_assert(WS_PROJ + (size_t)NTOK * DIN * 2 <= WS_OB && WS_OB + (size_t)NTOK * DM * 2 <= WS_XQ && WS_XQ + (size_t)NTOK * DM <= WS_X1B && WS_ACT + (size_t)NTOK * DFF * 2 <= WS_X1Q - 4096, "d_ws map");
static_assert(CW_WMAX + 2 * DFF <= CW_WMAX1 && CW_WMAX1 + DIN <= CW_W1CNT && CW_W1CNT * 4 < CTL_ZERO_BYTES && 1024 + 3456 <= CW_P3CNT && CW_P3CNT + 192 <= CW_WMAX4 && CW_WMAX4 + DM <= CW_GBAR && CW_GBAR + 8 * 128 <= CW_WMAX, "d_ws map");
constexpr int CW_BAR = 1024, XCD_BAR_WORDS_C = 3456;

constexpr int RING_BYTES = 131072, EPX_OFF = RING_BYTES, LDS_BYTES = 163840, MISC_OFF = LDS_BYTES - 512;
static_assert(att::D_END <= MISC_OFF && att::W_END <= MISC_OFF && EPX_OFF + 22528 <= MISC_OFF, "LDS map");

typedef GAS unsigned gu32;
#define RLX_AGENT __ATOMIC_RELAXED, __HIP_MEMORY_SCOPE_AGENT
#define LDS_WAIT() asm volatile("s_waitcnt lgkmcnt(0)" ::: "memory")

#define XB_TMO      128
#define XB_XCNT(j)  (256  + 64 * (j))
#define XB_XSUB(j)  (1280 + 64 * (j))
#define XB_XGEN(j)  (2304 + 64 * (j))
#define XB_TOP      3328
#define XB_TOPGEN   3392
#define XCD_BAR_WORDS 3456
#define XB_SPIN_CAP (1u << 22)
__device__ __forceinline__ unsigned xb_ld(unsigned* p)              { return __hip_atomic_load(p, __ATOMIC_RELAXED, __HIP_MEMORY_SCOPE_AGENT); }
__device__ __forceinline__ unsigned xb_add(unsigned* p, unsigned v) { return __hip_atomic_fetch_add(p, v, __ATOMIC_RELAXED, __HIP_MEMORY_SCOPE_AGENT); }
__device__ __forceinline__ unsigned xb_xcc_id() { return (unsigned)__builtin_amdgcn_s_getreg((3 << 11) | 20) & 0xFu; }
#define XB_SPIN(cond, bar) do { unsigned _sp = 0; while (cond) { __builtin_amdgcn_s_sleep(1); \
    if ((++_sp & 255u) == 0u) { if (xb_ld(&(bar)[XB_TMO])) break; if (_sp > XB_SPIN_CAP) { atomicAdd(&(bar)[XB_TMO], 1u); break; } } } } while (0)
struct XcdBarrier { unsigned* bar; unsigned x; volatile LAS unsigned* st; };
__device__ __forceinline__ XcdBarrier xcd_barrier_post(unsigned* bar, volatile LAS unsigned* st) {
    XcdBarrier b; b.bar = bar; b.x = xb_xcc_id(); b.st = st;
    if (threadIdx.x == 0) (void)xb_add(&bar[XB_XCNT(b.x)], 1u);
    return b;
}
__device__ __forceinline__ void xcd_barrier_complete(unsigned* bar, unsigned x, unsigned& nloc, unsigned& nx) {
    const unsigned G = gridDim.x * gridDim.y * gridDim.z;
    unsigned sum, cnt, mine, sp = 0u;
    for (;;) {
        sum = 0u; cnt = 0u; mine = 0u;
#pragma unroll
        for (unsigned j = 0; j < 16; ++j) { const unsigned c = xb_ld(&bar[XB_XCNT(j)]); sum += c; cnt += (c > 0u) ? 1u : 0u; mine = (j == x) ? c : mine; }
        if (sum == G) break;
        __builtin_amdgcn_s_sleep(1);
        if ((++sp & 255u) == 0u) { if (xb_ld(&bar[XB_TMO])) break; if (sp > XB_SPIN_CAP) { atomicAdd(&bar[XB_TMO], 1u); break; } }
    }
    nloc = mine > 0u ? mine : 1u; nx = cnt > 0u ? cnt : 1u;
}
__device__ __forceinline__ void xcd_barrier(const XcdBarrier& b) {
    asm volatile("s_waitcnt vmcnt(0)" ::: "memory");
    __syncthreads();
    if (threadIdx.x == 0) {
        unsigned* bar = b.bar;
        __builtin_amdgcn_s_waitcnt(0);
        unsigned nloc = b.st[0], nx = b.st[1];
        if (nloc == 0u) { xcd_barrier_complete(bar, b.x, nloc, nx); b.st[0] = nloc; b.st[1] = nx; }
        const unsigned old = xb_add(&bar[XB_XSUB(b.x)], 1u);
        const unsigned gen = old / nloc;
        if (old + 1u == (gen + 1u) * nloc) {
            __builtin_amdgcn_fence(__ATOMIC_RELEASE, "agent");
            asm volatile("s_waitcnt vmcnt(0)" ::: "memory");
            const unsigned og = xb_add(&bar[XB_TOP], 1u);
            const unsigned tg = og / nx;
            if (og + 1u == (tg + 1u) * nx) xb_add(&bar[XB_TOPGEN], 1u);
            else XB_SPIN(xb_ld(&bar[XB_TOPGEN]) == tg, bar);
            __builtin_amdgcn_fence(__ATOMIC_ACQUIRE, "agent");
            xb_add(&bar[XB_XGEN(b.x)], 1u);
            asm volatile("s_waitcnt vmcnt(0)" ::: "memory");
        } else {
            XB_SPIN(xb_ld(&bar[XB_XGEN(b.x)]) == gen, bar);
            __builtin_amdgcn_fence(__ATOMIC_ACQUIRE, "agent");
            asm volatile("s_waitcnt vmcnt(0)" ::: "memory");
        }
    }
    __syncthreads();
}

__device__ __forceinline__ void group_barrier(unsigned* gb, unsigned nmem, volatile LAS unsigned* ep) {
    asm volatile("s_waitcnt vmcnt(0)" ::: "memory");
    __syncthreads();
    if (threadIdx.x == 0) {
        __builtin_amdgcn_fence(__ATOMIC_RELEASE, "agent");
        asm volatile("s_waitcnt vmcnt(0)" ::: "memory");
        const unsigned e = ep[0]; ep[0] = e + 1u;
        const unsigned old = xb_add(&gb[0], 1u);
        if (old + 1u == (e + 1u) * nmem) xb_add(&gb[64], 1u);
        else { unsigned sp = 0; while (xb_ld(&gb[64]) == e) { __builtin_amdgcn_s_sleep(1); if (++sp > XB_SPIN_CAP) break; } }
        __builtin_amdgcn_fence(__ATOMIC_ACQUIRE, "agent");
        asm volatile("s_waitcnt vmcnt(0)" ::: "memory");
    }
    __syncthreads();
}

__device__ __forceinline__ float wave_sum(float v) {
#pragma unroll
    for (int o = 1; o < 64; o <<= 1) v += __shfl_xor(v, o);
    return v;
}
__device__ __forceinline__ unsigned f2bf(float f) { unsigned u = __builtin_bit_cast(unsigned, f); return (u + 0x7fffu + ((u >> 16) & 1u)) >> 16; }
__device__ __forceinline__ unsigned pk2(float lo, float hi) { return f2bf(lo) | (f2bf(hi) << 16); }
__device__ __forceinline__ void transpose_item(const float* W, int ld, int cbase, int K, int k0, bf16_t* WT, int nrow0, const float* fold, int foldmask, float fscale, int foldlim, LAS float* scr, int lane) {
    float wv[32];
#pragma unroll
    for (int i = 0; i < 32; ++i) wv[i] = W[(size_t)(k0 + 2 * i + (lane >> 5)) * ld + cbase + (lane & 31)];
#pragma unroll
    for (int i = 0; i < 32; ++i) { const int kk = 2 * i + (lane >> 5), k = k0 + kk;
        float f = 1.f; if (fold != nullptr && k < foldlim) f = fold[k & foldmask] * fscale;
        scr[kk * 33 + (lane & 31)] = wv[i] * f; }
    LDS_WAIT(); asm volatile("" ::: "memory");
    const int c = lane & 7;
#pragma unroll
    for (int j = 0; j < 4; ++j) { const int n = (lane >> 3) + 8 * j; const LAS float* s = scr + (8 * c) * 33 + n;
        u32x4 o; o.x = pk2(s[0 * 33], s[1 * 33]); o.y = pk2(s[2 * 33], s[3 * 33]); o.z = pk2(s[4 * 33], s[5 * 33]); o.w = pk2(s[6 * 33], s[7 * 33]);
        *(u32x4*)(WT + (size_t)(nrow0 + n) * K + k0 + 8 * c) = o; }
    LDS_WAIT(); asm volatile("" ::: "memory");
}

__device__ __forceinline__ void absmax_item(const float* W, int ld, int cbase, int k0, unsigned* wmax, const float* fold, int lane) {
    float wv[32];
#pragma unroll
    for (int i = 0; i < 32; ++i) wv[i] = W[(size_t)(k0 + 2 * i + (lane >> 5)) * ld + cbase + (lane & 31)];
    float m = 0.f;
#pragma unroll
    for (int i = 0; i < 32; ++i) m = __builtin_fmaxf(m, __builtin_fabsf(wv[i] * (fold ? fold[k0 + 2 * i + (lane >> 5)] : 1.f)));
    m = __builtin_fmaxf(m, __shfl_xor(m, 32));
    if (lane < 32) (void)__hip_atomic_fetch_max(wmax + lane, __float_as_uint(m), __ATOMIC_RELAXED, __HIP_MEMORY_SCOPE_AGENT);
}
__device__ __forceinline__ void quant_item(const float* W, int ld, int cbase, int K, int k0, signed char* WQ, int nrow0, const float* fold, const unsigned* wmax, LAS float* scr, int lane) {
    float wv[32];
#pragma unroll
    for (int i = 0; i < 32; ++i) wv[i] = W[(size_t)(k0 + 2 * i + (lane >> 5)) * ld + cbase + (lane & 31)];
    const float am = __uint_as_float(__hip_atomic_load(wmax + (lane & 31), __ATOMIC_RELAXED, __HIP_MEMORY_SCOPE_AGENT)); const float inv = am > 0.f ? 127.0f / am : 0.f;
#pragma unroll
    for (int i = 0; i < 32; ++i) { const int kk = 2 * i + (lane >> 5); scr[kk * 33 + (lane & 31)] = wv[i] * fold[k0 + kk] * inv; }
    LDS_WAIT(); asm volatile("" ::: "memory");
    const int n = lane >> 1, c = lane & 1; const LAS float* sp = scr + (32 * c) * 33 + n;
    u32x4 o0, o1;
    o0.x = q4(sp[0 * 33], sp[1 * 33], sp[2 * 33], sp[3 * 33]);     o0.y = q4(sp[4 * 33], sp[5 * 33], sp[6 * 33], sp[7 * 33]);
    o0.z = q4(sp[8 * 33], sp[9 * 33], sp[10 * 33], sp[11 * 33]);   o0.w = q4(sp[12 * 33], sp[13 * 33], sp[14 * 33], sp[15 * 33]);
    o1.x = q4(sp[16 * 33], sp[17 * 33], sp[18 * 33], sp[19 * 33]); o1.y = q4(sp[20 * 33], sp[21 * 33], sp[22 * 33], sp[23 * 33]);
    o1.z = q4(sp[24 * 33], sp[25 * 33], sp[26 * 33], sp[27 * 33]); o1.w = q4(sp[28 * 33], sp[29 * 33], sp[30 * 33], sp[31 * 33]);
    u32x4* dst = (u32x4*)(WQ + (size_t)(nrow0 + n) * K + k0 + 32 * c);
    dst[0] = o0; dst[1] = o1;
    LDS_WAIT(); asm volatile("" ::: "memory");
}

__device__ __forceinline__ void quantf8_item(const float* W, int ld, int cbase, int K, int k0, unsigned char* WQ, int nrow0, const unsigned* wmax, LAS float* scr, int lane) {
    float wv[32];
#pragma unroll
    for (int i = 0; i < 32; ++i) wv[i] = W[(size_t)(k0 + 2 * i + (lane >> 5)) * ld + cbase + (lane & 31)];
    const float am = __uint_as_float(__hip_atomic_load(wmax + (lane & 31), __ATOMIC_RELAXED, __HIP_MEMORY_SCOPE_AGENT)); const float inv = am > 0.f ? W8_TOP / am : 0.f;
#pragma unroll
    for (int i = 0; i < 32; ++i) { const int kk = 2 * i + (lane >> 5); scr[kk * 33 + (lane & 31)] = wv[i] * inv; }
    LDS_WAIT(); asm volatile("" ::: "memory");
    const int n = lane >> 1, c = lane & 1; const LAS float* sp = scr + (32 * c) * 33 + n;
    u32x4 o0, o1;
    o0.x = f8x4(sp[0 * 33], sp[1 * 33], sp[2 * 33], sp[3 * 33]);     o0.y = f8x4(sp[4 * 33], sp[5 * 33], sp[6 * 33], sp[7 * 33]);
    o0.z = f8x4(sp[8 * 33], sp[9 * 33], sp[10 * 33], sp[11 * 33]);   o0.w = f8x4(sp[12 * 33], sp[13 * 33], sp[14 * 33], sp[15 * 33]);
    o1.x = f8x4(sp[16 * 33], sp[17 * 33], sp[18 * 33], sp[19 * 33]); o1.y = f8x4(sp[20 * 33], sp[21 * 33], sp[22 * 33], sp[23 * 33]);
    o1.z = f8x4(sp[24 * 33], sp[25 * 33], sp[26 * 33], sp[27 * 33]); o1.w = f8x4(sp[28 * 33], sp[29 * 33], sp[30 * 33], sp[31 * 33]);
    u32x4* dst = (u32x4*)(WQ + (size_t)(nrow0 + n) * K + k0 + 32 * c);
    dst[0] = o0; dst[1] = o1;
    LDS_WAIT(); asm volatile("" ::: "memory");
}

struct Args { const float* in[22]; float* out; unsigned char* ws; int ph_lo, ph_hi, li, pad; };

__global__ void __launch_bounds__(NWAVES * 64, 2) hymba_fwd(Args args) {
    extern __shared__ __attribute__((aligned(16))) unsigned char lds_raw[];
    LAS unsigned char* lds = (LAS unsigned char*)lds_raw;
    volatile LAS unsigned* MISC = (volatile LAS unsigned*)(lds + MISC_OFF);
    const int tid = threadIdx.x, lane = tid & 63, wave = __builtin_amdgcn_readfirstlane(tid >> 6);
    const int G = gridDim.x; const int bx = blockIdx.x; const int vcu = (G % 8 == 0) ? (bx % 8) * (G / 8) + bx / 8 : bx;
    unsigned char* ws = args.ws;
    unsigned* ctl = (unsigned*)(ws + WS_CTL);
    const float* xp = args.in[0]; const float* xs = args.in[1];
    bf16_t* W1 = (bf16_t*)(ws + WS_W1); bf16_t* W2 = (bf16_t*)(ws + WS_W2); bf16_t* W3 = (bf16_t*)(ws + WS_W3); bf16_t* W4 = (bf16_t*)(ws + WS_W4);
    bf16_t* PROJ = (bf16_t*)(ws + WS_PROJ); bf16_t* X1B = (bf16_t*)(ws + WS_X1B); bf16_t* ACT = (bf16_t*)(ws + WS_ACT);
    bf16_t* OB = (bf16_t*)(ws + WS_OB);
    signed char* XQ = (signed char*)(ws + WS_XQ); float* FX = (float*)(ws + WS_FX); signed char* W1Q = (signed char*)(ws + WS_W1);
    for (int u = tid; u < 128; u += NWAVES * 64) ((LAS unsigned*)(lds + MISC_OFF))[u] = 0u;
    __syncthreads();
    XcdBarrier bar; bar.bar = ctl + CW_BAR + args.li * XCD_BAR_WORDS; bar.x = 0; bar.st = nullptr;
    if (MK_N_LAUNCHES != 6) bar = xcd_barrier_post(ctl + CW_BAR + args.li * XCD_BAR_WORDS, MISC + 8);
    const int lo = args.ph_lo, hi_ph = args.ph_hi;
#ifndef ONLY_PHASE
#define ONLY_PHASE -1
#endif
#define IN(k) ((ONLY_PHASE < 0 || ONLY_PHASE == (k)) && lo <= (k) && (k) < hi_ph)
#define BOTH(k) (IN(k) && IN((k) + 1))
#define GRID_BAR() do { if (MK_N_LAUNCHES != 6) xcd_barrier(bar); } while (0)
#define GROUP_BAR() do { if (MK_N_LAUNCHES != 6) { if (G == 256) group_barrier(ctl + CW_GBAR + (bx & 7) * 128, 32u, MISC + 12); else xcd_barrier(bar); } } while (0)

    if (IN(0)) {
        LAS float* scr = (LAS float*)(lds + wave * 16384);
        const int gw = vcu * NWAVES + wave, NGW = G * NWAVES;
        constexpr int I1 = (DM / 64) * (DIN / 32), I2 = (DM / 64) * (DM / 32), I3 = (DM / 64) * (2 * DFF / 32), I4 = (DFF / 64) * (DM / 32);
        for (int it = gw; it < I1 + I2 + I3 + I4; it += NGW) {
            int r = it;
            if (r < I1) { const int nblk = DIN / 32, kb = r / nblk, nb = r % nblk, n0 = 32 * nb, pn = n0 >> 8, p = n0 & 255, bj = p >> 7, wc = (p & 127) >> 5;
                absmax_item(args.in[3], DIN, 256 * pn + 64 * wc + 32 * bj, 64 * kb, ctl + CW_WMAX1 + n0, args.in[2], lane);
                asm volatile("s_waitcnt vmcnt(0)" ::: "memory"); if (lane == 0) (void)__hip_atomic_fetch_add(ctl + CW_W1CNT, 1u, __ATOMIC_RELAXED, __HIP_MEMORY_SCOPE_AGENT); continue; } r -= I1;
            if (r < I2) { const int nblk = DM / 32, kb = r / nblk, nb = r % nblk;
                const int n0 = 32 * nb, pn = n0 >> 8, p = n0 & 255, bj = p >> 7, wc = (p & 127) >> 5;
                transpose_item(args.in[15], DM, 256 * pn + 64 * wc + 32 * bj, DM, 64 * kb, W2, n0, args.in[10], 127, 1.0f - LAM_INIT, 512, scr, lane); continue; } r -= I2;
            if (r < I3) { const int nblk = 2 * DFF / 32, kb = r / nblk, nb = r % nblk, n0 = 32 * nb, pn = n0 >> 8, p = n0 & 255, bj = p >> 7, e0 = p & 127;
                absmax_item(bj ? args.in[18] : args.in[17], DFF, 128 * pn + e0, 64 * kb, ctl + CW_WMAX + n0, args.in[16], lane); continue; } r -= I3;
            { const int nblk = DM / 32, kb = r / nblk, nb = r % nblk;
                absmax_item(args.in[21], DM, 32 * nb, 64 * kb, ctl + CW_WMAX4 + 32 * nb, nullptr, lane); }
        }
        for (int m = gw; m < NTOK; m += 4 * NGW) {
            f32x4 v[4][4]; float ss[4]; int mr[4];
#pragma unroll
            for (int q = 0; q < 4; ++q) { int mm = m + q * NGW; mr[q] = mm; if (mm >= NTOK) mm = m;
                const float* xr = mm < TOK_P ? xp + (size_t)mm * DM : xs + (size_t)(mm - TOK_P) * DM;
#pragma unroll
                for (int j = 0; j < 4; ++j) v[q][j] = __builtin_nontemporal_load((const f32x4*)xr + 64 * j + lane); }
#pragma unroll
            for (int q = 0; q < 4; ++q) { ss[q] = 0.f;
#pragma unroll
                for (int j = 0; j < 4; ++j) ss[q] += dot4(v[q][j]); }
#pragma unroll
            for (int o = 1; o < 64; o <<= 1) {
#pragma unroll
                for (int q = 0; q < 4; ++q) ss[q] += __shfl_xor(ss[q], o); }
            float am[4];
#pragma unroll
            for (int q = 0; q < 4; ++q) { float a = 0.f;
#pragma unroll
                for (int j = 0; j < 4; ++j) a = __builtin_fmaxf(__builtin_fmaxf(a, __builtin_fmaxf(__builtin_fabsf(v[q][j][0]), __builtin_fabsf(v[q][j][1]))), __builtin_fmaxf(__builtin_fabsf(v[q][j][2]), __builtin_fabsf(v[q][j][3])));
                am[q] = a; }
#pragma unroll
            for (int o = 1; o < 64; o <<= 1) {
#pragma unroll
                for (int q = 0; q < 4; ++q) am[q] = __builtin_fmaxf(am[q], __shfl_xor(am[q], o)); }
#pragma unroll
            for (int q = 0; q < 4; ++q) if (mr[q] < NTOK) { const float ms = ss[q] * (1.f / DM) + EPS; const float r = __builtin_amdgcn_rsqf(ms);
                { const float inv = am[q] > 0.f ? 127.0f / am[q] : 0.f;
                  unsigned* oq = (unsigned*)(XQ + (size_t)mr[q] * DM) + lane;
#pragma unroll
                  for (int j = 0; j < 4; ++j) oq[64 * j] = q4(v[q][j][0] * inv, v[q][j][1] * inv, v[q][j][2] * inv, v[q][j][3] * inv);
                  if (lane == 0) { FX[mr[q]] = am[q] * r * (1.0f / 127.0f); ((float*)(ws + WS_X0S))[mr[q]] = am[q] * (1.0f / 127.0f); } }
            }
        }
        { unsigned sp = 0; while (__builtin_amdgcn_readfirstlane(__hip_atomic_load(ctl + CW_W1CNT, __ATOMIC_RELAXED, __HIP_MEMORY_SCOPE_AGENT)) < (unsigned)I1) { __builtin_amdgcn_s_sleep(2); if (++sp > (1u << 22)) break; }
          __builtin_amdgcn_fence(__ATOMIC_ACQUIRE, "agent"); }
        for (int r = gw; r < I1; r += NGW) { const int nblk = DIN / 32, kb = r / nblk, nb = r % nblk, n0 = 32 * nb, pn = n0 >> 8, p = n0 & 255, bj = p >> 7, wc = (p & 127) >> 5;
            quant_item(args.in[3], DIN, 256 * pn + 64 * wc + 32 * bj, DM, 64 * kb, W1Q, n0, args.in[2], ctl + CW_WMAX1 + n0, scr, lane); }
        if (BOTH(0)) GRID_BAR();
    }

    if (IN(1)) {
        {
            LAS float* scr = (LAS float*)(lds + wave * 16384);
            constexpr int I3 = (DM / 64) * (2 * DFF / 32), I4 = (DFF / 64) * (DM / 32), IT = I3 + I4;
            const int gx = bx & 7, lo_ = (int)((long)IT * (gx * (gx - 1) / 2) / 28), hi_ = (int)((long)IT * (gx * (gx + 1) / 2) / 28);
            for (int r = lo_ + (bx >> 3) * NWAVES + wave; r < hi_; r += (G / 8) * NWAVES) {
                if (r < I3) { const int nblk = 2 * DFF / 32, kb = r / nblk, nb = r % nblk, n0 = 32 * nb, pn = n0 >> 8, p = n0 & 255, bj = p >> 7, e0 = p & 127;
                    quant_item(bj ? args.in[18] : args.in[17], DFF, 128 * pn + e0, DM, 64 * kb, (signed char*)(ws + WS_W3), n0, args.in[16], ctl + CW_WMAX + n0, scr, lane); }
                else { const int r4 = r - I3, nblk = DM / 32, kb = r4 / nblk, nb = r4 % nblk;
                    quantf8_item(args.in[21], DM, 32 * nb, DFF, 64 * kb, (unsigned char*)(ws + WS_W4), 32 * nb, ctl + CW_WMAX4 + 32 * nb, scr, lane); } }
            __syncthreads(); }
        pg8::Gemm g{(const bf16_t*)XQ, (const bf16_t*)W1Q, DM / 2, 256}; pg8::StaticOrder S; S.init(NTOK / 256, DIN / 256, G, bx);
        { LAS float* gl = (LAS float*)(lds + EPX_OFF);
          if (tid < 256) { const int v = tid >> 6, d = tid & 63; gl[tid] = (v == 0 ? args.in[4] : v == 1 ? args.in[5] : v == 2 ? args.in[11] : args.in[12])[d]; }
          LDS_WAIT(); __syncthreads(); }
        pg8::EpiProj E{PROJ, (const LAS float*)(lds + EPX_OFF), FX, (const float*)(ctl + CW_WMAX1)};
        pg8::gemm_phase<pg8::EpiProj, pg8::StaticOrder, true, true, 1>(lds, g, S, E);
        if (BOTH(1)) GROUP_BAR();
    }

    if (IN(2)) {
        if (wave == 0) {
            const float a = args.in[6][lane] * args.in[7][lane], b2 = args.in[8][lane] * args.in[9][lane];
            const float sa = wave_sum(a), sb = wave_sum(b2);
            if (lane == 0) ((LAS float*)(lds + MISC_OFF))[16] = __expf(sa) - __expf(sb) + LAM_INIT;
        }
        LDS_WAIT(); __syncthreads();
        const float lam = ((const LAS float*)(lds + MISC_OFF))[16];
        const int per = (768 + G - 1) / G;
#ifndef NO_DIFF
        for (int i = 0; i < per; ++i) { const int u = vcu * per + i; if (u < 768) { const int bh = u >> 3, qb = u & 7;
            att::diff_unit(bh >> 2, bh & 3, qb, PROJ, OB, (LAS char*)lds, lam, args.in[14]); } }
#endif
#ifndef NO_WIN
        for (int i = 0; i < per; ++i) { const int u = vcu * per + i; if (u < 768) { const int bk = u >> 4, qb = u & 15;
            att::win_unit(bk >> 1, bk & 1, qb, PROJ, OB, (LAS char*)lds, args.in[14], args.in[13]); } }
#endif
        if (BOTH(2)) GROUP_BAR();
    }

    if (IN(3)) {
        pg8::Gemm g{OB, W2, DM, 256}; pg8::StaticOrder S; S.init(NTOK / 256, DM / 256, G, bx);
        pg8::EpiOut E{(const signed char*)(ws + WS_XQ), (const float*)(ws + WS_X0S), (float*)(ws + WS_FX), (LAS float*)(lds + EPX_OFF), (signed char*)(ws + WS_X1Q), (float*)(ws + WS_FA), (float*)(ws + WS_XS), ctl + CW_P3CNT};
        pg8::gemm_phase<pg8::EpiOut, pg8::StaticOrder>(lds, g, S, E);
        if (BOTH(3)) GRID_BAR();
    }

    if (IN(4)) {
        signed char* W3Q = (signed char*)(ws + WS_W3); signed char* X1Q = (signed char*)(ws + WS_X1Q); float* FA = (float*)(ws + WS_FA);
        pg8::Gemm g{(const bf16_t*)(X1Q - DM), (const bf16_t*)W3Q, DM / 2, 254}; pg8::StaticOrder S; S.init(194, 2 * DFF / 256, G, bx);
        pg8::EpiFfn E{(unsigned char*)ACT, FA, (const float*)(ctl + CW_WMAX), args.in[19], args.in[20], (LAS float*)(lds + EPX_OFF)};
        pg8::gemm_phase<pg8::EpiFfn, pg8::StaticOrder, true, true, 1>(lds, g, S, E);
        if (BOTH(4)) GRID_BAR();
    }

    if (IN(5)) {
        pg8::Gemm g{ACT, W4, DFF / 2, 256}; pg8::StaticOrder S; S.init(NTOK / 256, DM / 256, G, bx, 1);
        pg8::EpiDown E{(const signed char*)(ws + WS_X1Q), (const float*)(ws + WS_FX), args.out, (const float*)(ctl + CW_WMAX4)};
        pg8::gemm_phase<pg8::EpiDown, pg8::StaticOrder, true, true, 2>(lds, g, S, E);
    }
#undef IN
#undef BOTH
#undef GRID_BAR
}

extern "C" void kernel_launch(void* const* d_in, const int* in_sizes, int n_in, void* d_out, int out_size, void* d_ws, size_t ws_size, hipStream_t stream) {
    static int grid = 0;
    if (grid == 0) {
        if (n_in != 22 || in_sizes[0] != TOK_P * DM || in_sizes[1] != (NTOK - TOK_P) * DM || out_size != NTOK * DM || ws_size < WS_END) {
            fprintf(stderr, "kernel_launch: shape mismatch (n_in %d, in0 %d, in1 %d, out %d, ws %zu; need ws >= %zu)\n", n_in, n_in > 0 ? in_sizes[0] : -1, n_in > 1 ? in_sizes[1] : -1, out_size, ws_size, (size_t)WS_END); grid = -1; return; }
        int dev = 0, cus = 0;
        if (hipGetDevice(&dev) != hipSuccess || hipDeviceGetAttribute(&cus, hipDeviceAttributeMultiprocessorCount, dev) != hipSuccess) { fprintf(stderr, "kernel_launch: device query failed\n"); grid = -1; return; }
        if (hipFuncSetAttribute((const void*)hymba_fwd, hipFuncAttributeMaxDynamicSharedMemorySize, LDS_BYTES) != hipSuccess) { fprintf(stderr, "kernel_launch: hipFuncSetAttribute failed\n"); grid = -1; return; }
        int per_cu = 0;
        if (hipOccupancyMaxActiveBlocksPerMultiprocessor(&per_cu, (const void*)hymba_fwd, NWAVES * 64, LDS_BYTES) != hipSuccess || per_cu < 1)
            fprintf(stderr, "kernel_launch: note: occupancy query reports %d workgroups per CU\n", per_cu);
        (void)hipGetLastError();
        if (cus < 256) { fprintf(stderr, "kernel_launch: %d CUs; this kernel's unit schedule (co-running tile owners in the out-projection epilogue) is built for 256\n", cus); grid = -1; return; }
        grid = 256;
    }
    if (grid < 0) return;
    (void)hipMemsetAsync((char*)d_ws + WS_CTL, 0, CTL_ZERO_BYTES, stream);
    Args a{};
    for (int i = 0; i < 22; ++i) a.in[i] = (const float*)d_in[i];
    a.out = (float*)d_out; a.ws = (unsigned char*)d_ws;
#ifndef PROBE_DUP
#define PROBE_DUP -1
#endif
    constexpr int NL = (PROBE_DUP >= 0) ? 3 : MK_N_LAUNCHES;
    for (int li = 0; li < NL; ++li) {
        if (PROBE_DUP >= 0) {
            a.ph_lo = li == 0 ? 0 : (li == 1 ? PROBE_DUP : PROBE_DUP + 1); a.ph_hi = li == 2 ? 6 : PROBE_DUP + 1; a.li = li;
        } else { a.ph_lo = (NL == 6) ? li : 0; a.ph_hi = (NL == 6) ? li + 1 : 6; a.li = (NL == 6) ? 0 : li; }
        hipLaunchKernelGGL(hymba_fwd, dim3(grid), dim3(NWAVES * 64), LDS_BYTES, stream, a);
        const hipError_t le = hipPeekAtLastError();
        if (le != hipSuccess) { fprintf(stderr, "kernel_launch: launch %d failed: %s\n", li, hipGetErrorName(le)); break; }
    }
}
```

Before: 1.185 ms.

## Vectorise epilogues, replace counter sync with polled partials, rework softmax rescale trigger

Bundles many independent changes. Epilogues now use packed f32x2 FMAs and byte-permute packing for int8 quantisation, with wider 16-byte loads and stores in the out-projection epilogue. The per-tile counter barrier is replaced by polling nonzero partial sums in a zeroed workspace region, which moves the control block and enlarges the memset. The FFN conv/SiLU folds the log2e scaling into its weights and only applies boundary masking near sequence edges. Attention triggers rescaling on the row-sum exceeding a threshold rather than the row max, builds constant bias tiles with an MFMA, and changes the W2 transpose layout and down-GEMM ordering. The new sync relies on stored values never being exactly zero, which a small epsilon guards, and the rescale heuristic changes numerics.

Result: faster. 1.123 ms (-5.2%).

```diff
diff --git a/kernel.hip b/kernel.hip
--- a/kernel.hip
+++ b/kernel.hip
@@ -33,7 +33,11 @@
 
 __device__ __forceinline__ unsigned q4(float a, float b, float c, float d) {
     const unsigned ua = __float_as_uint(a + 12582912.0f), ub = __float_as_uint(b + 12582912.0f), uc = __float_as_uint(c + 12582912.0f), ud = __float_as_uint(d + 12582912.0f);
-    return (ua & 0xffu) | ((ub & 0xffu) << 8) | ((uc & 0xffu) << 16) | (ud << 24);
+    return __builtin_amdgcn_perm(__builtin_amdgcn_perm(ud, uc, 0x0c0c0400u), __builtin_amdgcn_perm(ub, ua, 0x0c0c0400u), 0x05040100u);
+}
+__device__ __forceinline__ unsigned q4s(f32x4 v, f32x2 i2, f32x2 m) {
+    const f32x2 lo = __builtin_elementwise_fma((f32x2){v[0], v[1]}, i2, m), hi = __builtin_elementwise_fma((f32x2){v[2], v[3]}, i2, m);
+    return __builtin_amdgcn_perm(__builtin_amdgcn_perm(__float_as_uint(hi.y), __float_as_uint(hi.x), 0x0c0c0400u), __builtin_amdgcn_perm(__float_as_uint(lo.y), __float_as_uint(lo.x), 0x0c0c0400u), 0x05040100u);
 }
 __device__ __forceinline__ unsigned f8x4(float a, float b, float c, float d) {
     int w = 0;
@@ -98,7 +102,12 @@
                 f32x4 v00 = __builtin_convertvector(__builtin_bit_cast(v4i32_t, acc[ai][0][m][0]), f32x4) * (csw[0][0] * fxr), v01 = __builtin_convertvector(__builtin_bit_cast(v4i32_t, acc[ai][0][m][1]), f32x4) * (csw[0][1] * fxr);
                 f32x4 v10 = __builtin_convertvector(__builtin_bit_cast(v4i32_t, acc[ai][1][m][0]), f32x4) * (csw[1][0] * fxr), v11 = __builtin_convertvector(__builtin_bit_cast(v4i32_t, acc[ai][1][m][1]), f32x4) * (csw[1][1] * fxr);
                 float rn = 1.f;
-                if (nrm) { float ss = (dot4(v00) + dot4(v01)) + (dot4(v10) + dot4(v11)); ss += __shfl_xor(ss, 16); ss += __shfl_xor(ss, 32); rn = __builtin_amdgcn_rsqf(ss * (1.0f / 64.0f) + EPS); }
+                if (nrm) {
+                    f32x2 qa = (f32x2){v00[0], v00[1]} * (f32x2){v00[0], v00[1]}, qb = (f32x2){v00[2], v00[3]} * (f32x2){v00[2], v00[3]};
+                    qa = __builtin_elementwise_fma((f32x2){v01[0], v01[1]}, (f32x2){v01[0], v01[1]}, qa); qb = __builtin_elementwise_fma((f32x2){v01[2], v01[3]}, (f32x2){v01[2], v01[3]}, qb);
+                    qa = __builtin_elementwise_fma((f32x2){v10[0], v10[1]}, (f32x2){v10[0], v10[1]}, qa); qb = __builtin_elementwise_fma((f32x2){v10[2], v10[3]}, (f32x2){v10[2], v10[3]}, qb);
+                    qa = __builtin_elementwise_fma((f32x2){v11[0], v11[1]}, (f32x2){v11[0], v11[1]}, qa); qb = __builtin_elementwise_fma((f32x2){v11[2], v11[3]}, (f32x2){v11[2], v11[3]}, qb);
+                    qa += qb; float ss = qa.x + qa.y; ss += __shfl_xor(ss, 16); ss += __shfl_xor(ss, 32); rn = __builtin_amdgcn_rsqf(ss * (1.0f / 64.0f) + EPS); }
                 v00 = v00 * rn * gv[0][0]; v01 = v01 * rn * gv[0][1]; v10 = v10 * rn * gv[1][0]; v11 = v11 * rn * gv[1][1];
                 bf16_t* rowp = base + (size_t)(ai * HALF + m * 16) * DIN;
                 const u32x4 pa = pack8(v00, v01), pb = pack8(v10, v11);
@@ -120,28 +129,32 @@
     __device__ __forceinline__ void operator()(f32x4 (&acc)[2][2][4][2], const Unit& u, int wr, int wc, int fr, int fq, int lane) const {
         asm volatile("" : "+v"(fr), "+v"(fq));
         const int rowbase = u.pm * BM;
-        const int col0 = u.pn * BM + wc * 64 + 8 * fq;
+        const int col0 = u.pn * BM + wc * 64 + 16 * fq;
+        u32x4 xva[2][4]; float s0a[2][4];
+#pragma unroll
+        for (int ai = 0; ai < 2; ++ai)
+#pragma unroll
+            for (int m = 0; m < 4; ++m) { const size_t row = (size_t)(rowbase + ai * HALF + wr * 64 + m * 16 + fr); const signed char* xr = xq0 + row * DM + col0;
+                s0a[ai][m] = sx0[row];
+                xva[ai][m] = *(const u32x4*)xr; }
 #pragma unroll
         for (int ai = 0; ai < 2; ++ai) {
-            u32x2 xv[4][2]; float s0[4];
-#pragma unroll
-            for (int m = 0; m < 4; ++m) { const size_t row = (size_t)(rowbase + ai * HALF + wr * 64 + m * 16 + fr); const signed char* xr = xq0 + row * DM + col0;
-                s0[m] = sx0[row];
-#pragma unroll
-                for (int bj = 0; bj < 2; ++bj) xv[m][bj] = *(const u32x2*)(xr + bj * 32); }
+            const u32x4 (&xv)[4] = xva[ai]; const float (&s0)[4] = s0a[ai];
 #pragma unroll
             for (int m = 0; m < 4; ++m) {
-                const int rl = ai * HALF + wr * 64 + m * 16 + fr; float s = 0.f, am = 0.f;
+                const int rl = ai * HALF + wr * 64 + m * 16 + fr; float s = 0.f, am = 0.f; f32x2 s2 = {0.f, 0.f}, t2 = {0.f, 0.f};
 #pragma unroll
                 for (int bj = 0; bj < 2; ++bj) {
-                    const int wx = (int)xv[m][bj].x, wy = (int)xv[m][bj].y; f32x4 x0, x1;
+                    const int wx = (int)(bj ? xv[m].z : xv[m].x), wy = (int)(bj ? xv[m].w : xv[m].y); f32x4 x0, x1;
                     x0[0] = (float)((wx << 24) >> 24); x0[1] = (float)((wx << 16) >> 24); x0[2] = (float)((wx << 8) >> 24); x0[3] = (float)(wx >> 24);
                     x1[0] = (float)((wy << 24) >> 24); x1[1] = (float)((wy << 16) >> 24); x1[2] = (float)((wy << 8) >> 24); x1[3] = (float)(wy >> 24);
                     const f32x4 o0 = x0 * s0[m] + acc[ai][bj][m][0], o1 = x1 * s0[m] + acc[ai][bj][m][1];
                     acc[ai][bj][m][0] = o0; acc[ai][bj][m][1] = o1;
 #pragma unroll
-                    for (int i = 0; i < 4; ++i) am = __builtin_fmaxf(am, __builtin_fmaxf(__builtin_fabsf(o0[i]), __builtin_fabsf(o1[i])));
-                    s += dot4(o0) + dot4(o1); }
+                    for (int i = 0; i < 4; ++i) am = __builtin_fmaxf(__builtin_fmaxf(am, __builtin_fabsf(o0[i])), __builtin_fabsf(o1[i]));
+                    s2 = __builtin_elementwise_fma((f32x2){o0[0], o0[1]}, (f32x2){o0[0], o0[1]}, s2); t2 = __builtin_elementwise_fma((f32x2){o0[2], o0[3]}, (f32x2){o0[2], o0[3]}, t2);
+                    s2 = __builtin_elementwise_fma((f32x2){o1[0], o1[1]}, (f32x2){o1[0], o1[1]}, s2); t2 = __builtin_elementwise_fma((f32x2){o1[2], o1[3]}, (f32x2){o1[2], o1[3]}, t2); }
+                s2 += t2; s = s2.x + s2.y;
                 s += __shfl_xor(s, 16); s += __shfl_xor(s, 32);
                 am = __builtin_fmaxf(am, __shfl_xor(am, 16)); am = __builtin_fmaxf(am, __shfl_xor(am, 32));
                 if (fq == 0) { xl[rl * 8 + wc] = s; xl[rl * 8 + 4 + wc] = am; }
@@ -152,32 +165,31 @@
         if (t < 256) {
             const f32x4 q = *(const LAS f32x4*)(xl + t * 8), a4 = *(const LAS f32x4*)(xl + t * 8 + 4);
             float* sl = xs + ((size_t)(rowbase + t) * 4 + u.pn) * 2;
-            __hip_atomic_store(sl, (q[0] + q[1]) + (q[2] + q[3]), __ATOMIC_RELAXED, __HIP_MEMORY_SCOPE_AGENT);
-            __hip_atomic_store(sl + 1, __builtin_fmaxf(__builtin_fmaxf(a4[0], a4[1]), __builtin_fmaxf(a4[2], a4[3])), __ATOMIC_RELAXED, __HIP_MEMORY_SCOPE_AGENT);
-            asm volatile("s_waitcnt vmcnt(0)" ::: "memory");
-            if (lane == 0) (void)__hip_atomic_fetch_add(cnt + u.pm, 1u, __ATOMIC_RELAXED, __HIP_MEMORY_SCOPE_AGENT);
-        }
-        if (t < 64) {
-            unsigned sp = 0; while (__builtin_amdgcn_readfirstlane(__hip_atomic_load(cnt + u.pm, __ATOMIC_RELAXED, __HIP_MEMORY_SCOPE_AGENT)) < 16u) { __builtin_amdgcn_s_sleep(1); if (++sp > (1u << 22)) break; }
-        }
-        asm volatile("s_waitcnt lgkmcnt(0)" ::: "memory"); __builtin_amdgcn_s_barrier(); asm volatile("" ::: "memory");
-        if (t < 256) {
-            const float* sl = xs + (size_t)(rowbase + t) * 8; float ss = 0.f, am = 0.f;
-#pragma unroll
-            for (int j = 0; j < 4; ++j) { ss += __hip_atomic_load(sl + 2 * j, __ATOMIC_RELAXED, __HIP_MEMORY_SCOPE_AGENT); am = __builtin_fmaxf(am, __hip_atomic_load(sl + 2 * j + 1, __ATOMIC_RELAXED, __HIP_MEMORY_SCOPE_AGENT)); }
+            __hip_atomic_store(sl, (q[0] + q[1]) + (q[2] + q[3]) + 1e-30f, __ATOMIC_RELAXED, __HIP_MEMORY_SCOPE_AGENT);
+            __hip_atomic_store(sl + 1, __builtin_fmaxf(__builtin_fmaxf(a4[0], a4[1]), __builtin_fmaxf(a4[2], a4[3])) + 1e-30f, __ATOMIC_RELAXED, __HIP_MEMORY_SCOPE_AGENT);
+            const float* sr = xs + (size_t)(rowbase + t) * 8; float ss = 0.f, am = 0.f; unsigned sp = 0;
+            while (true) { float v0 = __hip_atomic_load(sr + 0, __ATOMIC_RELAXED, __HIP_MEMORY_SCOPE_AGENT), v1 = __hip_atomic_load(sr + 1, __ATOMIC_RELAXED, __HIP_MEMORY_SCOPE_AGENT),
+                                 v2 = __hip_atomic_load(sr + 2, __ATOMIC_RELAXED, __HIP_MEMORY_SCOPE_AGENT), v3 = __hip_atomic_load(sr + 3, __ATOMIC_RELAXED, __HIP_MEMORY_SCOPE_AGENT),
+                                 v4 = __hip_atomic_load(sr + 4, __ATOMIC_RELAXED, __HIP_MEMORY_SCOPE_AGENT), v5 = __hip_atomic_load(sr + 5, __ATOMIC_RELAXED, __HIP_MEMORY_SCOPE_AGENT),
+                                 v6 = __hip_atomic_load(sr + 6, __ATOMIC_RELAXED, __HIP_MEMORY_SCOPE_AGENT), v7 = __hip_atomic_load(sr + 7, __ATOMIC_RELAXED, __HIP_MEMORY_SCOPE_AGENT);
+                const bool ok = (v0 != 0.f) & (v1 != 0.f) & (v2 != 0.f) & (v3 != 0.f) & (v4 != 0.f) & (v5 != 0.f) & (v6 != 0.f) & (v7 != 0.f);
+                ss = (v0 + v2) + (v4 + v6); am = __builtin_fmaxf(__builtin_fmaxf(v1, v3), __builtin_fmaxf(v5, v7));
+                if (__all(ok) || ++sp > (1u << 20)) break;
+                __builtin_amdgcn_s_sleep(1); }
             xl[2048 + t] = am > 0.f ? 127.0f / am : 0.f;
             if (u.pn == 0) { fa[rowbase + t] = __builtin_amdgcn_rsqf(ss * (1.0f / DM) + EPS) * am * (1.0f / 127.0f); sx1[rowbase + t] = am * (1.0f / 127.0f); }
         }
         asm volatile("s_waitcnt lgkmcnt(0)" ::: "memory"); __builtin_amdgcn_s_barrier(); asm volatile("" ::: "memory");
+        f32x2 mg2 = {12582912.0f, 12582912.0f}; asm volatile("" : "+v"(mg2));
 #pragma unroll
         for (int ai = 0; ai < 2; ++ai)
 #pragma unroll
             for (int m = 0; m < 4; ++m) { const int rl = ai * HALF + wr * 64 + m * 16 + fr; const float inv = xl[2048 + rl];
                 signed char* qp = x1q + (size_t)(rowbase + rl) * DM + col0;
-#pragma unroll
-                for (int bj = 0; bj < 2; ++bj) { const f32x4 b0 = acc[ai][bj][m][0] * inv, b1 = acc[ai][bj][m][1] * inv;
-                    u32x2 o; o.x = q4(b0[0], b0[1], b0[2], b0[3]); o.y = q4(b1[0], b1[1], b1[2], b1[3]);
-                    *(u32x2*)(qp + 32 * bj) = o; } }
+                u32x4 o;
+                f32x2 i2 = {inv, inv}; asm volatile("" : "+v"(i2));
+                o.x = q4s(acc[ai][0][m][0], i2, mg2); o.y = q4s(acc[ai][0][m][1], i2, mg2); o.z = q4s(acc[ai][1][m][0], i2, mg2); o.w = q4s(acc[ai][1][m][1], i2, mg2);
+                *(u32x4*)qp = o; }
     }
 };
 
@@ -217,6 +229,7 @@
 };
 
 template <int CTRL> __device__ __forceinline__ float dppz(float x) { return __builtin_bit_cast(float, __builtin_amdgcn_update_dpp(0, __builtin_bit_cast(int, x), CTRL, 0xf, 0xf, true)); }
+template <int CTRL> __device__ __forceinline__ float dppo(float old, float x) { return __builtin_bit_cast(float, __builtin_amdgcn_update_dpp(__builtin_bit_cast(int, old), __builtin_bit_cast(int, x), CTRL, 0xf, 0xf, false)); }
 struct EpiFfn {
     static constexpr bool PERM = true;
     unsigned char* act; const float* fa; const float* swm; const float* cw; const float* cb; LAS float* xl;
@@ -233,26 +246,27 @@
     __device__ __forceinline__ void conv_rows(const f32x4 (&acc)[2][2][4][2], const f32x4 (&w0)[2], const f32x4 (&w1)[2], const f32x4 (&w2)[2], const f32x4 (&bb)[2],
                                               int tok, int rl, int G, int xc, int fr, int ch0) const {
         const bool pcut = MASK && (tok & (SEQ - 1)) == 0, ncut = MASK && (tok & (SEQ - 1)) == SEQ - 1;
-        f32x4 r0, r1;
-#pragma unroll
-        for (int n = 0; n < 2; ++n) { f32x4 res;
+        f32x2 rr[4];
+#pragma unroll
+        for (int n = 0; n < 2; ++n) {
             f32x4 ex = (f32x4){0.f, 0.f, 0.f, 0.f};
-            if (M == 0) { if (G > 0) ex = *(const LAS f32x4*)(xl + (2 * (G - 1) + 1) * 128 + xc + 4 * n); ex = fr == 0 ? ex : (f32x4){0.f, 0.f, 0.f, 0.f}; }
-            if (M == 3) { if (G < 3) ex = *(const LAS f32x4*)(xl + (2 * (G + 1)) * 128 + xc + 4 * n); ex = fr == 15 ? ex : (f32x4){0.f, 0.f, 0.f, 0.f}; }
-#pragma unroll
-            for (int i = 0; i < 4; ++i) {
-                const float own = acc[AI][0][M][n][i];
-                float pr = dppz<0x111>(own);
-                pr += (M > 0) ? dppz<0x10F>(acc[AI][0][M > 0 ? M - 1 : 0][n][i]) : ex[i];
-                float nx = dppz<0x101>(own);
-                nx += (M < 3) ? dppz<0x11F>(acc[AI][0][M < 3 ? M + 1 : 3][n][i]) : ex[i];
-                if (MASK) { pr = pcut ? 0.f : pr; nx = ncut ? 0.f : nx; }
-                const float uc = fmaf(w0[n][i], pr, fmaf(w1[n][i], own, fmaf(w2[n][i], nx, bb[n][i])));
-                const float sg = uc * __builtin_amdgcn_rcpf(1.0f + __builtin_amdgcn_exp2f(-LOG2E * uc));
-                res[i] = sg * acc[AI][1][M][n][i] * ACT8_SCALE;
-            }
-            if (n == 0) r0 = res; else r1 = res; }
-        if (rl != 0 && rl != 255 && tok < NTOK) { u32x2 o; o.x = f8x4(r0[0], r0[1], r0[2], r0[3]); o.y = f8x4(r1[0], r1[1], r1[2], r1[3]); *(u32x2*)(act + (size_t)tok * DFF + ch0) = o; }
+            if (M == 0) ex = *(const LAS f32x4*)(xl + ((2 * (G - 1) + 1) & 7) * 128 + xc + 4 * n);
+            if (M == 3) ex = *(const LAS f32x4*)(xl + ((2 * (G + 1)) & 7) * 128 + xc + 4 * n);
+#pragma unroll
+            for (int h = 0; h < 2; ++h) { const int i = 2 * h;
+                const f32x4 gv = acc[AI][0][M][n], gp = acc[AI][0][M > 0 ? M - 1 : 0][n], gn = acc[AI][0][M < 3 ? M + 1 : 3][n], uv = acc[AI][1][M][n];
+                const f32x2 own = {gv[i], gv[i + 1]};
+                const f32x2 p0 = (M > 0) ? (f32x2){dppz<0x10F>(gp[i]), dppz<0x10F>(gp[i + 1])} : (f32x2){ex[i], ex[i + 1]};
+                f32x2 pr = {dppo<0x111>(p0.x, gv[i]), dppo<0x111>(p0.y, gv[i + 1])};
+                const f32x2 n0 = (M < 3) ? (f32x2){dppz<0x11F>(gn[i]), dppz<0x11F>(gn[i + 1])} : (f32x2){ex[i], ex[i + 1]};
+                f32x2 nx = {dppo<0x101>(n0.x, gv[i]), dppo<0x101>(n0.y, gv[i + 1])};
+                if (MASK) { pr = pcut ? (f32x2){0.f, 0.f} : pr; nx = ncut ? (f32x2){0.f, 0.f} : nx; }
+                const f32x2 a0 = {w0[n][i], w0[n][i + 1]}, a1 = {w1[n][i], w1[n][i + 1]}, a2 = {w2[n][i], w2[n][i + 1]}, ab = {bb[n][i], bb[n][i + 1]};
+                const f32x2 uc = __builtin_elementwise_fma(a0, pr, __builtin_elementwise_fma(a1, own, __builtin_elementwise_fma(a2, nx, ab)));
+                const f32x2 dn = (f32x2){__builtin_amdgcn_exp2f(uc.x), __builtin_amdgcn_exp2f(uc.y)} + 1.0f;
+                const f32x2 rc = {__builtin_amdgcn_rcpf(dn.x), __builtin_amdgcn_rcpf(dn.y)};
+                rr[2 * n + h] = uc * rc * (f32x2){uv[i], uv[i + 1]}; } }
+        if (rl != 0 && rl != 255 && tok < NTOK) { u32x2 o; o.x = f8x4(rr[0].x, rr[0].y, rr[1].x, rr[1].y); o.y = f8x4(rr[2].x, rr[2].y, rr[3].x, rr[3].y); *(u32x2*)(act + (size_t)tok * DFF + ch0) = o; }
     }
     __device__ __forceinline__ void operator()(f32x4 (&acc)[2][2][4][2], const Unit& u, int wr, int wc, int fr, int fq, int lane) const {
         const int ch0 = u.pn * 128 + wc * 32 + 8 * fq;
@@ -261,7 +275,7 @@
         const int xc = wc * 32 + 8 * fql;
         f32x4 su[2];
 #pragma unroll
-        for (int n = 0; n < 2; ++n) su[n] = *(const LAS f32x4*)(xl + 1280 + 128 + xc + 4 * n) * (1.0f / 127.0f);
+        for (int n = 0; n < 2; ++n) su[n] = *(const LAS f32x4*)(xl + 1280 + 128 + xc + 4 * n) * (-ACT8_SCALE / (127.0f * LOG2E));
 #pragma unroll
         for (int ai = 0; ai < 2; ++ai)
 #pragma unroll
@@ -275,12 +289,14 @@
             if (fr == 0) { *(LAS f32x4*)(xl + (2 * G) * 128 + xc) = acc[ai][0][0][0]; *(LAS f32x4*)(xl + (2 * G) * 128 + xc + 4) = acc[ai][0][0][1]; }
             if (fr == 15) { *(LAS f32x4*)(xl + (2 * G + 1) * 128 + xc) = acc[ai][0][3][0]; *(LAS f32x4*)(xl + (2 * G + 1) * 128 + xc + 4) = acc[ai][0][3][1]; } }
         asm volatile("s_waitcnt lgkmcnt(0)" ::: "memory"); __builtin_amdgcn_s_barrier(); asm volatile("" ::: "memory"); __builtin_amdgcn_sched_barrier(0);
+        const int wru = __builtin_amdgcn_readfirstlane(wr);
         f32x4 w0[2], w1[2], w2[2], bb[2];
 #pragma unroll
-        for (int n = 0; n < 2; ++n) { const LAS float* wl = xl + 5120 + xc + 4 * n; const f32x4 sgc = *(const LAS f32x4*)(xl + 1280 + xc + 4 * n) * (1.0f / 127.0f);
-            w0[n] = *(const LAS f32x4*)(wl) * sgc; w1[n] = *(const LAS f32x4*)(wl + 128) * sgc; w2[n] = *(const LAS f32x4*)(wl + 256) * sgc; bb[n] = *(const LAS f32x4*)(wl + 384); }
-#define FFN_ROWS(AI, M) do { const int tb_ = tok0 + AI * HALF + wr * 64 + M * 16; const int G_ = 2 * AI + wr; \
-        conv_rows<AI, M, true>(acc, w0, w1, w2, bb, tb_ + fr, AI * HALF + wr * 64 + M * 16 + fr, G_, xc, fr, ch0); \
+        for (int n = 0; n < 2; ++n) { const LAS float* wl = xl + 5120 + xc + 4 * n; const f32x4 sgc = *(const LAS f32x4*)(xl + 1280 + xc + 4 * n) * (-LOG2E / 127.0f);
+            w0[n] = *(const LAS f32x4*)(wl) * sgc; w1[n] = *(const LAS f32x4*)(wl + 128) * sgc; w2[n] = *(const LAS f32x4*)(wl + 256) * sgc; bb[n] = *(const LAS f32x4*)(wl + 384) * -LOG2E; }
+#define FFN_ROWS(AI, M) do { const int tb_ = tok0 + AI * HALF + wru * 64 + M * 16; const int G_ = 2 * AI + wr;     \
+        if (((tb_ + 16) & (SEQ - 1)) <= 16) conv_rows<AI, M, true>(acc, w0, w1, w2, bb, tb_ + fr, AI * HALF + wr * 64 + M * 16 + fr, G_, xc, fr, ch0); \
+        else conv_rows<AI, M, false>(acc, w0, w1, w2, bb, tb_ + fr, AI * HALF + wr * 64 + M * 16 + fr, G_, xc, fr, ch0); \
         if ((M) & 1) __builtin_amdgcn_sched_barrier(0); } while (0)
         FFN_ROWS(0, 0); FFN_ROWS(0, 1); FFN_ROWS(0, 2); FFN_ROWS(0, 3); FFN_ROWS(1, 0); FFN_ROWS(1, 1); FFN_ROWS(1, 2); FFN_ROWS(1, 3);
 #undef FFN_ROWS
@@ -492,7 +508,7 @@
 #define MX3(a, b, c) __builtin_fmaxf(__builtin_fmaxf((a), (b)), (c))
 #define EX(v) __builtin_amdgcn_exp2f(v)
 #define MFMA32(a, b, c) __builtin_amdgcn_mfma_f32_32x32x16_bf16((a), (b), (c), 0, 0, 0)
-constexpr float THRL = 6.0f;
+constexpr float THRL = 6.0f, SUMTHR = 1024.0f;
 __device__ __forceinline__ float rowmax32(const f32x16& C0, const f32x16& C1) {
     float a = MX3(C0[0], C0[1], C1[0]), b = MX3(C0[2], C0[3], C1[1]); a = MX3(a, C1[2], C1[3]);
 #pragma unroll
@@ -556,7 +572,7 @@
 #define PAF(k) __builtin_bit_cast(bf16x8, pw##k)
 #define VFR(i) (bf16x8){vlo[(i) % 6][0], vlo[(i) % 6][1], vlo[(i) % 6][2], vlo[(i) % 6][3], vhi[(i) % 6][0], vhi[(i) % 6][1], vhi[(i) % 6][2], vhi[(i) % 6][3]}
 #define VRD(i, VS) do { const LAS char* vq_ = ((((i) & 3) & 1) ? vpo : vpe) + (VS) + (((i) & 3) >> 1) * 8192 + ((i) >> 2) * 2048; vlo[(i) % 6] = vtr(vq_); vhi[(i) % 6] = vtr(vq_ + 1024); } while (0)
-#define GAPA(g, CC, QI, KB, A0, A1, A2, A3, W0, W1, PW) do { CC = MFMA32(kf[(g) & 3], qr[QI], CC); if ((g) + 4 < 8) KRD((g) + 4, KB); sacc += A0; sacc += A1; sacc += A2; sacc += A3; PIN(sacc); W0; W1; PIN(PW); SBAR(); } while (0)
+#define GAPA(g, CC, QI, KB, A0, A1, A2, A3, W0, W1, PW) do { CC = MFMA32(kf[(g) & 3], qr[QI], CC); if ((g) + 4 < 8) KRD((g) + 4, KB); sacc += (f32x2){A0, A1}; sacc += (f32x2){A2, A3}; PIN(sacc); W0; W1; PIN(PW); SBAR(); } while (0)
 #define GAPB(i, X, B, VB, KN, PRE) do { o[(i) & 3] = MFMA32(PAF_SEL(i), VFR(i), o[(i) & 3]); X[B] = EX(X[B]); X[(B) + 1] = EX(X[(B) + 1]); PIN(X); if ((i) + 5 < 16) VRD((i) + 5, VB); \
     if ((PRE) && (i) >= 8 && (i) < 12) KRD((i) - 8, KN); SBAR(); } while (0)
 #define PAF_SEL(i) (((i) >> 2) == 0 ? PAF(0) : ((i) >> 2) == 1 ? PAF(1) : ((i) >> 2) == 2 ? PAF(2) : PAF(3))
@@ -564,9 +580,14 @@
     { const int d_ = (t) * 64 - qa; \
       if (d_ > -154 && d_ < 122) { const LAS float* t_ = tb + (d_ + 256 + 4 * hi - r32); \
         _Pragma("unroll") for (int r = 0; r < 16; ++r) { C0[r] = t_[(r & 3) + 8 * (r >> 2)] - mhat; C1[r] = t_[32 + (r & 3) + 8 * (r >> 2)] - mhat; } } \
-      else { const float cs_ = (d_ < 0 ? cL : cR) - mhat; _Pragma("unroll") for (int r = 0; r < 16; ++r) { C0[r] = cs_; C1[r] = cs_; } } } \
+      else { const float cs_ = (d_ < 0 ? cL : cR) - mhat; \
+          \
+        const unsigned hb_ = cvtpk(cs_, 0.f) & 0xffffu; const float lo_ = cs_ - __uint_as_float(hb_ << 16); \
+        u32x4 cbw_ = {hi == 0 ? (hb_ | (cvtpk(lo_, 0.f) << 16)) : 0u, 0u, 0u, 0u}, onw_ = {hi == 0 ? 0x3f803f80u : 0u, 0u, 0u, 0u}; \
+        C0 = MFMA32(__builtin_bit_cast(bf16x8, onw_), __builtin_bit_cast(bf16x8, cbw_), f32x16{}); asm volatile("" : "+v"(cbw_));     \
+        C1 = MFMA32(__builtin_bit_cast(bf16x8, onw_), __builtin_bit_cast(bf16x8, cbw_), f32x16{}); } } \
     PIN(C0); PIN(C1); SBAR(); \
-    float sacc = (P0[0] + P0[1]); \
+    f32x2 sacc = {P0[0], P0[1]};     \
     GAPA(0, C0, 0, KB, P0[2],  P0[3],  P0[4],  P0[5],  pw0[0] = PKW(P0, 0),  pw0[1] = PKW(P0, 2),  pw0); \
     GAPA(1, C1, 0, KB, P0[6],  P0[7],  P0[8],  P0[9],  pw0[2] = PKW(P0, 4),  pw0[3] = PKW(P0, 6),  pw0); \
     GAPA(2, C0, 1, KB, P0[10], P0[11], P0[12], P0[13], pw1[0] = PKW(P0, 8),  pw1[1] = PKW(P0, 10), pw1); \
@@ -575,10 +596,11 @@
     GAPA(5, C1, 2, KB, P1[6],  P1[7],  P1[8],  P1[9],  pw2[2] = PKW(P1, 4),  pw2[3] = PKW(P1, 6),  pw2); \
     GAPA(6, C0, 3, KB, P1[10], P1[11], P1[12], P1[13], pw3[0] = PKW(P1, 8),  pw3[1] = PKW(P1, 10), pw3); \
     GAPA(7, C1, 3, KB, P1[14], P1[15], 0.f,    0.f,    pw3[2] = PKW(P1, 12), pw3[3] = PKW(P1, 14), pw3); \
-    l_reg += sacc; \
+    const float ts_ = sacc.x + sacc.y; l_reg += ts_; \
     VRD(0, VB); VRD(1, VB); VRD(2, VB); VRD(3, VB); VRD(4, VB); \
-    { const float rm = rowmax32(C0, C1); resc = false; \
-      if (__builtin_expect(__any(rm > THRL), 0)) { const float dl = __builtin_fmaxf(rm, 0.f); mhat += dl; \
+    { resc = false;     \
+      if (__builtin_expect(__any(ts_ > SUMTHR), 0)) { auto sw_ = __builtin_amdgcn_permlane32_swap(__float_as_uint(ts_), __float_as_uint(ts_), false, false); \
+        const float rs_ = __uint_as_float(sw_[0]) + __uint_as_float(sw_[1]); const float dl = rs_ > 1.f ? __builtin_amdgcn_logf(rs_) : 0.f; mhat += dl; \
         _Pragma("unroll") for (int r = 0; r < 16; ++r) { C0[r] -= dl; C1[r] -= dl; } \
         const float f = EX(-dl); l_reg *= f; if (hi == 0) wsf[r32] = f; resc = true; } } \
     SBAR(); \
@@ -790,7 +812,7 @@
 }
 
 constexpr size_t MiB = 1u << 20;
-constexpr size_t WS_CTL = 0, CTL_ZERO_BYTES = 64 * 1024;
+constexpr size_t WS_CTL = 24 * MiB + 1536 * 1024, CTL_ZERO_BYTES = 64 * 1024;
 constexpr size_t WS_W1 = 1 * MiB;
 constexpr size_t WS_W2 = WS_W1 + (size_t)DIN * DM * 2;
 constexpr size_t WS_W3 = WS_W2 + (size_t)DM * DM * 2;
@@ -907,10 +929,12 @@
 }
 __device__ __forceinline__ unsigned f2bf(float f) { unsigned u = __builtin_bit_cast(unsigned, f); return (u + 0x7fffu + ((u >> 16) & 1u)) >> 16; }
 __device__ __forceinline__ unsigned pk2(float lo, float hi) { return f2bf(lo) | (f2bf(hi) << 16); }
+template <bool S16 = false>
 __device__ __forceinline__ void transpose_item(const float* W, int ld, int cbase, int K, int k0, bf16_t* WT, int nrow0, const float* fold, int foldmask, float fscale, int foldlim, LAS float* scr, int lane) {
     float wv[32];
-#pragma unroll
-    for (int i = 0; i < 32; ++i) wv[i] = W[(size_t)(k0 + 2 * i + (lane >> 5)) * ld + cbase + (lane & 31)];
+    const int cl = S16 ? 16 * ((lane & 31) >> 3) + (lane & 7) : (lane & 31);
+#pragma unroll
+    for (int i = 0; i < 32; ++i) wv[i] = W[(size_t)(k0 + 2 * i + (lane >> 5)) * ld + cbase + cl];
 #pragma unroll
     for (int i = 0; i < 32; ++i) { const int kk = 2 * i + (lane >> 5), k = k0 + kk;
         float f = 1.f; if (fold != nullptr && k < foldlim) f = fold[k & foldmask] * fscale;
@@ -1011,7 +1035,7 @@
                 asm volatile("s_waitcnt vmcnt(0)" ::: "memory"); if (lane == 0) (void)__hip_atomic_fetch_add(ctl + CW_W1CNT, 1u, __ATOMIC_RELAXED, __HIP_MEMORY_SCOPE_AGENT); continue; } r -= I1;
             if (r < I2) { const int nblk = DM / 32, kb = r / nblk, nb = r % nblk;
                 const int n0 = 32 * nb, pn = n0 >> 8, p = n0 & 255, bj = p >> 7, wc = (p & 127) >> 5;
-                transpose_item(args.in[15], DM, 256 * pn + 64 * wc + 32 * bj, DM, 64 * kb, W2, n0, args.in[10], 127, 1.0f - LAM_INIT, 512, scr, lane); continue; } r -= I2;
+                transpose_item<true>(args.in[15], DM, 256 * pn + 64 * wc + 8 * bj, DM, 64 * kb, W2, n0, args.in[10], 127, 1.0f - LAM_INIT, 512, scr, lane); continue; } r -= I2;
             if (r < I3) { const int nblk = 2 * DFF / 32, kb = r / nblk, nb = r % nblk, n0 = 32 * nb, pn = n0 >> 8, p = n0 & 255, bj = p >> 7, e0 = p & 127;
                 absmax_item(bj ? args.in[18] : args.in[17], DFF, 128 * pn + e0, 64 * kb, ctl + CW_WMAX + n0, args.in[16], lane); continue; } r -= I3;
             { const int nblk = DM / 32, kb = r / nblk, nb = r % nblk;
@@ -1114,7 +1138,7 @@
     }
 
     if (IN(5)) {
-        pg8::Gemm g{ACT, W4, DFF / 2, 256}; pg8::StaticOrder S; S.init(NTOK / 256, DM / 256, G, bx, 1);
+        pg8::Gemm g{ACT, W4, DFF / 2, 256}; pg8::StaticOrder S; S.init(NTOK / 256, DM / 256, G, bx, 0);
         pg8::EpiDown E{(const signed char*)(ws + WS_X1Q), (const float*)(ws + WS_FX), args.out, (const float*)(ctl + CW_WMAX4)};
         pg8::gemm_phase<pg8::EpiDown, pg8::StaticOrder, true, true, 2>(lds, g, S, E);
     }
@@ -1139,7 +1163,7 @@
         grid = 256;
     }
     if (grid < 0) return;
-    (void)hipMemsetAsync((char*)d_ws + WS_CTL, 0, CTL_ZERO_BYTES, stream);
+    (void)hipMemsetAsync((char*)d_ws + WS_XS, 0, (WS_CTL - WS_XS) + CTL_ZERO_BYTES, stream);
     Args a{};
     for (int i = 0; i < 22; ++i) a.in[i] = (const float*)d_in[i];
     a.out = (float*)d_out; a.ws = (unsigned char*)d_ws;
```
